# Kernel optimization log

Measured on AMD Instinct MI355X. Metric: run time of the kernel, lower is better.

The kernel has to match this reference:

```python
"""One inference step (DEPTH layers) of a hybrid decoder: parallel dilated sliding-window attention (ALiBi) and RWKV-7 time mixing on a shared RMS-normalised input, merged by per-channel sigmoid gates, followed by a squared-ReLU MLP and a final RMSNorm.

Inputs:
  x_prompt (BATCH, SEQ, D_MODEL), x_sample (DEC_BATCH, DEC_SEQ, D_MODEL)
  cache_kv_w128  (DEPTH, DEC_BATCH, min(128, PAST_LEN),  2, HG, HEAD_DIM)   last window rows of k/v, group (128,1)
  cache_kv_w512  (DEPTH, DEC_BATCH, min(512, PAST_LEN),  2, HG, HEAD_DIM)   group (512,4)
  cache_kv_w2048 (DEPTH, DEC_BATCH, min(2048, PAST_LEN), 2, HG, HEAD_DIM)   group (2048,16)
  state_wkv   (DEPTH, DEC_BATCH, RWKV_HEADS, RWKV_N, RWKV_N)  RWKV-7 matrix state S[v, k]
  state_shift (DEPTH, DEC_BATCH, SHIFT_WIDTH)  previous token's projected RWKV columns (token shift)
  then the weights.
Returns the tuple
  (y_prompt (BATCH,SEQ,D), y_sample (DEC_BATCH,DEC_SEQ,D),
   kv128_p (DEPTH,BATCH,min(128,SEQ),2,HG,HEAD_DIM), kv512_p (..min(512,SEQ)..), kv2048_p (..min(2048,SEQ)..),
   wkv_p (DEPTH,BATCH,RWKV_HEADS,RWKV_N,RWKV_N), shift_p (DEPTH,BATCH,SHIFT_WIDTH),
   kv128_s (DEPTH,DEC_BATCH,DEC_SEQ,2,HG,HEAD_DIM), kv512_s, kv2048_s (same shape),
   wkv_s (DEPTH,DEC_BATCH,RWKV_HEADS,RWKV_N,RWKV_N), shift_s (DEPTH,DEC_BATCH,SHIFT_WIDTH)).
kv*_p are the last window rows the prompt leaves behind; kv*_s are the DEC_SEQ new rows to append to each window buffer.
"""
import jax, jax.numpy as jnp
from jax import lax

D_MODEL = 1024
BATCH = 8
SEQ = 2048
DEPTH = 1
DEC_BATCH = 32
DEC_SEQ = 1
PAST_LEN = 16384

HEAD_DIM = 64
ATTN_GROUPS = ((128, 1), (512, 4), (2048, 16))
N_GROUPS = 3
HG = 4
N_ATTN_HEADS = N_GROUPS * HG
ATTN_WIDTH = N_ATTN_HEADS * HEAD_DIM
ATTN_OUT_WIDTH = HG * HEAD_DIM
BAND = 128
RWKV_N = 64
RWKV_WIDTH = D_MODEL // 2
RWKV_HEADS = RWKV_WIDTH // RWKV_N
DECAY_LORA = 64
AAA_LORA = 64
GATE_LORA = 128
SHIFT_WIDTH = 3 * RWKV_WIDTH + DECAY_LORA + AAA_LORA + GATE_LORA
D_FF = 4 * D_MODEL
IN_WIDTH = 3 * ATTN_WIDTH + SHIFT_WIDTH + 2 * D_MODEL
NORM_EPS = 1e-6
GN_EPS = 64e-5
NEG_INF = -1e30


def rms_norm(x, g):
    xf = x.astype(jnp.float32)
    y = xf * lax.rsqrt(jnp.mean(xf * xf, axis=-1, keepdims=True) + NORM_EPS)
    return (y * g.astype(jnp.float32)).astype(x.dtype)


def alibi_slopes():
    h = jnp.arange(1, N_ATTN_HEADS + 1, dtype=jnp.float32)
    return jnp.exp2(-8.0 * h / N_ATTN_HEADS)


def dilated_attn_prompt(q, k, v, dil, slopes):
    """q,k,v (B,S,H,Dh). Query t reads t, t-dil, ..., t-BAND*dil (>=0). Residue classes mod dil
    are gathered by stride, then a banded block pattern (current + previous 128-block) is used.
    Returns out (B,S,H,Dh) f32 and log-sum-exp (B,S,H) f32."""
    B, S, H, Dh = q.shape
    f32 = jnp.float32
    span = dil * BAND
    Sp = -(-S // span) * span
    L = Sp // dil
    nb = L // BAND

    def to_blocks(t):
        t = jnp.pad(t.astype(f32), ((0, 0), (0, Sp - S), (0, 0), (0, 0)))
        t = t.reshape(B, L, dil, H, Dh).transpose(0, 2, 1, 3, 4)
        return t.reshape(B, dil, nb, BAND, H, Dh)

    def with_prev(t):
        prev = jnp.concatenate([jnp.zeros_like(t[:, :, :1]), t[:, :, :-1]], axis=2)
        return jnp.concatenate([prev, t], axis=3)

    qb, kb, vb = to_blocks(q), to_blocks(k), to_blocks(v)
    k2, v2 = with_prev(kb), with_prev(vb)
    s = jnp.einsum('brnqhd,brnkhd->brnhqk', qb, k2) * (HEAD_DIM ** -0.5)
    qi = jnp.arange(BAND)[:, None]
    kj = jnp.arange(2 * BAND)[None, :]
    delta = BAND + qi - kj
    band = (delta >= 0) & (delta <= BAND)
    valid = band[None] & ((jnp.arange(nb)[:, None, None] > 0) | (kj[None] >= BAND))
    bias = -slopes[:, None, None] * (delta * dil).astype(f32)[None]
    s = jnp.where(valid[None, None, :, None], s + bias, NEG_INF)
    lse = jax.nn.logsumexp(s, axis=-1)
    p = jnp.exp(s - lse[..., None])
    o = jnp.einsum('brnhqk,brnkhd->brnqhd', p, v2)
    o = o.reshape(B, dil, L, H, Dh).transpose(0, 2, 1, 3, 4).reshape(B, Sp, H, Dh)[:, :S]
    lse = lse.transpose(0, 1, 2, 4, 3).reshape(B, dil, L, H).transpose(0, 2, 1, 3).reshape(B, Sp, H)[:, :S]
    return o, lse


def dilated_attn_sample(q, k_new, v_new, kv_buf, dil, slopes):
    """q,k_new,v_new (B,T,H,Dh); kv_buf (B,Lb,2,H,Dh) holds positions PAST_LEN-Lb..PAST_LEN-1.
    Keys at strides of dil gathered from [buffer ; new rows]."""
    B, T, H, Dh = q.shape
    f32 = jnp.float32
    Lb = kv_buf.shape[1]
    k_all = jnp.concatenate([kv_buf[:, :, 0].astype(f32), k_new.astype(f32)], axis=1)
    v_all = jnp.concatenate([kv_buf[:, :, 1].astype(f32), v_new.astype(f32)], axis=1)
    m = jnp.arange(BAND + 1)
    idx = Lb + jnp.arange(T)[:, None] - dil * m[None, :]
    valid = idx >= 0
    idx = jnp.maximum(idx, 0)
    kg = k_all[:, idx]
    vg = v_all[:, idx]
    s = jnp.einsum('bthd,btmhd->bthm', q.astype(f32), kg) * (HEAD_DIM ** -0.5)
    s = s - slopes[None, None, :, None] * (m * dil).astype(f32)[None, None, None, :]
    s = jnp.where(valid[None, :, None, :], s, NEG_INF)
    lse = jax.nn.logsumexp(s, axis=-1)
    p = jnp.exp(s - lse[..., None])
    o = jnp.einsum('bthm,btmhd->bthd', p, vg)
    return o, lse


def wkv_scan(r, decay, k, v, a_vec, b_vec, S0):
    """Per-token RWKV-7 recurrence. Inputs (B,T,H,N) f32, S0 (B,H,N,N) indexed [v, k].
    S_t = S_{t-1} diag(w_t) + (S_{t-1} a_t) b_t^T + v_t k_t^T ;  y_t = S_t r_t."""
    def step(S, inp):
        r_t, w_t, k_t, v_t, a_t, b_t = inp
        sa = jnp.einsum('bhvk,bhk->bhv', S, a_t)
        S = S * w_t[:, :, None, :] + sa[..., None] * b_t[:, :, None, :] + v_t[..., None] * k_t[:, :, None, :]
        y = jnp.einsum('bhvk,bhk->bhv', S, r_t)
        return S, y
    xs = tuple(t.transpose(1, 0, 2, 3) for t in (r, decay, k, v, a_vec, b_vec))
    S, ys = lax.scan(step, S0.astype(jnp.float32), xs)
    return ys.transpose(1, 0, 2, 3), S


def rwkv_mix(zb, S0, w):
    """zb (B,T,SHIFT_WIDTH): token-shifted RWKV columns of the combined projection."""
    B, T, _ = zb.shape
    H, N, R = RWKV_HEADS, RWKV_N, RWKV_WIDTH
    zf = zb.astype(jnp.float32)
    r, k, v, zw, za, zg = jnp.split(zf, [R, 2 * R, 3 * R, 3 * R + DECAY_LORA, 3 * R + DECAY_LORA + AAA_LORA], axis=-1)
    w_log = -jax.nn.softplus(-(w['w0'] + jnp.tanh(zw) @ w['w_lora_up'])) - 0.5
    decay = jnp.exp(-jnp.exp(w_log))
    a = jax.nn.sigmoid(w['a0'] + za @ w['a_lora_up'])
    g = jax.nn.sigmoid(zg) @ w['g_lora_up']
    kk = (k * w['k_k']).reshape(B, T, H, N)
    kk = kk / jnp.maximum(jnp.sqrt(jnp.sum(kk * kk, axis=-1, keepdims=True)), 1e-12)
    k = k * (1.0 + (a - 1.0) * w['k_a'])
    hd = lambda t: t.reshape(B, T, H, N)
    r_h, k_h, v_h, a_h, d_h = hd(r), hd(k), hd(v), hd(a), hd(decay)
    y, S = wkv_scan(r_h, d_h, k_h, v_h, -kk, kk * a_h, S0)
    mu = jnp.mean(y, axis=-1, keepdims=True)
    var = jnp.mean(jnp.square(y - mu), axis=-1, keepdims=True)
    yn = ((y - mu) * lax.rsqrt(var + GN_EPS)).reshape(B, T, R) * w['gn_g'] + w['gn_b']
    bonus = (jnp.sum(r_h * k_h * w['r_k'], axis=-1, keepdims=True) * v_h).reshape(B, T, R)
    return ((yn + bonus) * g).astype(zb.dtype), S


def block(x, kv_bufs, S0, shift_prev, w):
    """One trunk layer. kv_bufs None -> prompt (fresh sequences); else tuple of window buffers."""
    B, T, _ = x.shape
    h = rms_norm(x, w['norm1_g'])
    z = h @ w['w_in']
    za, zb, zg = jnp.split(z, [3 * ATTN_WIDTH, 3 * ATTN_WIDTH + SHIFT_WIDTH], axis=-1)
    q, k, v = [t.reshape(B, T, N_ATTN_HEADS, HEAD_DIM) for t in jnp.split(za, 3, axis=-1)]
    slopes = alibi_slopes()
    outs, lses, kv_new = [], [], []
    for gi, (win, dil) in enumerate(ATTN_GROUPS):
        sl = slice(gi * HG, (gi + 1) * HG)
        qg, kg, vg = q[:, :, sl], k[:, :, sl], v[:, :, sl]
        if kv_bufs is None:
            o, l = dilated_attn_prompt(qg, kg, vg, dil, slopes[sl])
            rows = min(win, T)
            kv_new.append(jnp.stack([kg[:, T - rows:], vg[:, T - rows:]], axis=2))
        else:
            o, l = dilated_attn_sample(qg, kg, vg, kv_bufs[gi], dil, slopes[sl])
            kv_new.append(jnp.stack([kg, vg], axis=2))
        outs.append(o)
        lses.append(l)
    wts = jax.nn.softmax(jnp.stack(lses), axis=0)
    attn = jnp.sum(wts[..., None] * jnp.stack(outs), axis=0).reshape(B, T, ATTN_OUT_WIDTH).astype(x.dtype)
    z_prev = jnp.concatenate([shift_prev[:, None].astype(zb.dtype), zb[:, :-1]], axis=1)
    zb_mix = zb + (z_prev - zb) * w['mu_shift']
    rwkv, S = rwkv_mix(zb_mix, S0, w)
    gate = jax.nn.sigmoid((zg + w['b_gate']).astype(jnp.float32))
    gate_a, gate_b = gate[..., :D_MODEL], gate[..., D_MODEL:]
    merged = gate_a * (attn @ w['w_proj_a']) + gate_b * (rwkv @ w['w_proj_b'])
    x = x + merged.astype(x.dtype) @ w['w_out']
    hm = rms_norm(x, w['norm2_g'])
    x = x + jnp.square(jax.nn.relu(hm @ w['w_up'])) @ w['w_down']
    return x, kv_new[0], kv_new[1], kv_new[2], S, zb[:, -1]


def setup_inputs(seed: int = 0) -> dict:
    key = jax.random.key(seed)
    ks = list(jax.random.split(key, 40))
    f32 = jnp.float32

    def nrm(i, shape, scale):
        return scale * jax.random.normal(ks[i], shape, f32)

    def unif(i, shape, lo, hi):
        return jax.random.uniform(ks[i], shape, f32, lo, hi)

    Dd = DEPTH
    buf = lambda win: min(win, PAST_LEN)
    return {
        "x_prompt": nrm(0, (BATCH, SEQ, D_MODEL), 1.0),
        "x_sample": nrm(1, (DEC_BATCH, DEC_SEQ, D_MODEL), 1.0),
        "cache_kv_w128": nrm(2, (Dd, DEC_BATCH, buf(128), 2, HG, HEAD_DIM), 1.0),
        "cache_kv_w512": nrm(3, (Dd, DEC_BATCH, buf(512), 2, HG, HEAD_DIM), 1.0),
        "cache_kv_w2048": nrm(4, (Dd, DEC_BATCH, buf(2048), 2, HG, HEAD_DIM), 1.0),
        "state_wkv": nrm(5, (Dd, DEC_BATCH, RWKV_HEADS, RWKV_N, RWKV_N), 0.3),
        "state_shift": nrm(6, (Dd, DEC_BATCH, SHIFT_WIDTH), 1.0),
        "norm1_g": 1.0 + nrm(7, (Dd, D_MODEL), 0.05),
        "w_in": nrm(8, (Dd, D_MODEL, IN_WIDTH), D_MODEL ** -0.5),
        "b_gate": nrm(9, (Dd, 2 * D_MODEL), 0.1),
        "mu_shift": unif(10, (Dd, SHIFT_WIDTH), 0.0, 1.0),
        "w0": unif(11, (Dd, RWKV_WIDTH), -6.0, -0.5),
        "w_lora_up": nrm(12, (Dd, DECAY_LORA, RWKV_WIDTH), DECAY_LORA ** -0.5),
        "a0": nrm(13, (Dd, RWKV_WIDTH), 0.5),
        "a_lora_up": nrm(14, (Dd, AAA_LORA, RWKV_WIDTH), AAA_LORA ** -0.5),
        "g_lora_up": nrm(15, (Dd, GATE_LORA, RWKV_WIDTH), GATE_LORA ** -0.5),
        "k_k": 0.85 + nrm(16, (Dd, RWKV_WIDTH), 0.05),
        "k_a": 1.0 + nrm(17, (Dd, RWKV_WIDTH), 0.05),
        "r_k": nrm(18, (Dd, RWKV_HEADS, RWKV_N), 0.3),
        "gn_g": 1.0 + nrm(19, (Dd, RWKV_WIDTH), 0.05),
        "gn_b": nrm(20, (Dd, RWKV_WIDTH), 0.02),
        "w_proj_a": nrm(21, (Dd, ATTN_OUT_WIDTH, D_MODEL), ATTN_OUT_WIDTH ** -0.5),
        "w_proj_b": nrm(22, (Dd, RWKV_WIDTH, D_MODEL), RWKV_WIDTH ** -0.5),
        "w_out": nrm(23, (Dd, D_MODEL, D_MODEL), D_MODEL ** -0.5),
        "norm2_g": 1.0 + nrm(24, (Dd, D_MODEL), 0.05),
        "w_up": nrm(25, (Dd, D_MODEL, D_FF), D_MODEL ** -0.5),
        "w_down": nrm(26, (Dd, D_FF, D_MODEL), D_FF ** -0.5),
        "normf_g": 1.0 + nrm(27, (D_MODEL,), 0.05),
    }


def reference(x_prompt, x_sample, cache_kv_w128, cache_kv_w512, cache_kv_w2048, state_wkv, state_shift,
              norm1_g, w_in, b_gate, mu_shift, w0, w_lora_up, a0, a_lora_up, g_lora_up, k_k, k_a, r_k,
              gn_g, gn_b, w_proj_a, w_proj_b, w_out, norm2_g, w_up, w_down, normf_g):
    B = x_prompt.shape[0]
    xp, xs = x_prompt, x_sample
    per_p, per_s = [], []
    for l in range(DEPTH):
        w = dict(norm1_g=norm1_g[l], w_in=w_in[l], b_gate=b_gate[l], mu_shift=mu_shift[l], w0=w0[l],
                 w_lora_up=w_lora_up[l], a0=a0[l], a_lora_up=a_lora_up[l], g_lora_up=g_lora_up[l],
                 k_k=k_k[l], k_a=k_a[l], r_k=r_k[l], gn_g=gn_g[l], gn_b=gn_b[l], w_proj_a=w_proj_a[l],
                 w_proj_b=w_proj_b[l], w_out=w_out[l], norm2_g=norm2_g[l], w_up=w_up[l], w_down=w_down[l])
        S0p = jnp.zeros((B, RWKV_HEADS, RWKV_N, RWKV_N), jnp.float32)
        sh0p = jnp.zeros((B, SHIFT_WIDTH), xp.dtype)
        out_p = block(xp, None, S0p, sh0p, w)
        xp = out_p[0]
        per_p.append(out_p[1:])
        out_s = block(xs, (cache_kv_w128[l], cache_kv_w512[l], cache_kv_w2048[l]), state_wkv[l], state_shift[l], w)
        xs = out_s[0]
        per_s.append(out_s[1:])
    y_prompt = rms_norm(xp, normf_g)
    y_sample = rms_norm(xs, normf_g)
    kv128_p = jnp.stack([e[0] for e in per_p])
    kv512_p = jnp.stack([e[1] for e in per_p])
    kv2048_p = jnp.stack([e[2] for e in per_p])
    wkv_p = jnp.stack([e[3] for e in per_p])
    shift_p = jnp.stack([e[4] for e in per_p])
    kv128_s = jnp.stack([e[0] for e in per_s])
    kv512_s = jnp.stack([e[1] for e in per_s])
    kv2048_s = jnp.stack([e[2] for e in per_s])
    wkv_s = jnp.stack([e[3] for e in per_s])
    shift_s = jnp.stack([e[4] for e in per_s])
    return (y_prompt, y_sample, kv128_p, kv512_p, kv2048_p, wkv_p, shift_p, kv128_s, kv512_s, kv2048_s, wkv_s, shift_s)
```

## Files before the change

kernel.hip:

```cpp
#include <hip/hip_runtime.h>
#include <hip/hip_cooperative_groups.h>
#include <cstdio>
#include <cstdint>
namespace cg = cooperative_groups;
namespace pg8 {
#define PG8_LAS __attribute__((address_space(3)))
typedef unsigned short bf16_t;
typedef short bf16x8 __attribute__((ext_vector_type(8)));
typedef float f32x4 __attribute__((ext_vector_type(4)));
typedef unsigned u32x4 __attribute__((ext_vector_type(4)));
constexpr int BM = 256, BK = 64, HALF = 128, HTB = HALF * BK * 2  , STAGE_BYTES = 8 * HTB, NXCD = 8, WGM = 8;

__host__ __device__ __forceinline__ int lds_byte(int r, int c) { const int st = (r >> 4) * 2 + (c >> 5), rr = r & 15, cc = c & 31, ob = rr * 64 + cc * 2; return st * 1024 + (ob ^ (((ob >> 9) & 1) << 5)); }
__host__ __device__ __forceinline__ void stage_rc(int b, int& R, int& C) { const int st = b / 1024, sb = b % 1024, swz = sb ^ (((sb >> 9) & 1) << 5); R = (st >> 1) * 16 + swz / 64; C = (st & 1) * 32 + (swz % 64) / 2; }
__host__ __device__ __forceinline__ int perm32(int rho) { const int n = rho >> 4, i = rho & 15; return 8 * (i >> 2) + 4 * n + (i & 3); }

struct Unit { int pm, pn; };
struct Gemm { const bf16_t* A; const bf16_t* Bt; int M, N, K; };

struct StaticOrder {
    int nM, nN, nwg, G, c;
    __host__ __device__ void init(int M, int N, int G_, int c_) { nM = M / BM; nN = N / BM; nwg = nM * nN; G = G_; c = c_; }
    __host__ __device__ bool next(int i, Unit& u) const {
        const long L = (long)i * G + c; if (L >= nwg) return false;
        int wgid = (int)L; { const int q = nwg / NXCD, r = nwg % NXCD, xcd = wgid % NXCD, off = wgid / NXCD; wgid = (xcd < r ? xcd * (q + 1) : r * (q + 1) + (xcd - r) * q) + off; }
        const int nig = WGM * nN, gid = wgid / nig, fm = gid * WGM, gsz = (nM - fm) < WGM ? (nM - fm) : WGM;
        u.pm = fm + ((wgid % nig) % gsz); u.pn = (wgid % nig) / gsz; return true;
    }
    __device__ __forceinline__ void a_ready(const Unit&) const {}
    __device__ __forceinline__ void done(const Unit&) const {}
};

__device__ __forceinline__ unsigned cvt_pk_bf16(float lo, float hi) { unsigned r; asm volatile("v_cvt_pk_bf16_f32 %0, %1, %2" : "=v"(r) : "v"(lo), "v"(hi)); return r; }
template <class Epi, class Sched, bool ALIGN_EPI = false, bool SP2 = false>
__device__ __forceinline__ void gemm_phase(PG8_LAS unsigned char* lds, const Gemm g, const Sched& S, const Epi& E) {
    const int tid = threadIdx.x, wid = __builtin_amdgcn_readfirstlane(tid >> 6), lane = tid & 63, wr = wid >> 2, wc = wid & 3, fr = lane & 15, fq = lane >> 4;
    const int K = g.K, nt = K / BK;
    unsigned voffA[2], voffB[2];
#pragma unroll
    for (int i = 0; i < 2; ++i) { int R, C; stage_rc(tid * 16 + i * 8192, R, C); const int Rb = Epi::PERM ? ((R & ~31) + perm32(R & 31)) : R;
        voffA[i] = (unsigned)(R * K + C) * 2u; voffB[i] = (unsigned)(Rb * K + C) * 2u; }
    const size_t kstep = (size_t)(BK * 2);
    const size_t hstep = (size_t)HALF * K * 2;
    const size_t tstep = 2 * hstep;
    const unsigned ldsw = (unsigned)wid * 1024u;
    const int aoff = lds_byte(wr * 64 + fr, fq * 8), boff = lds_byte(wc * 32 + fr, fq * 8);
#define PG8_SA(b, h) (((b) * 2 + (h)) * HTB)
#define PG8_SB(b, h) ((4 + (b) * 2 + (h)) * HTB)
#define PG8_STAGE(bufoff, gbase, voff) do { _Pragma("unroll") for (int _i = 0; _i < 2; ++_i) \
        __builtin_amdgcn_global_load_lds((const unsigned*)((const char*)(gbase) + (voff)[_i]), (PG8_LAS unsigned*)(lds + (bufoff) + ldsw + _i * 8192), 16, 0, 0); } while (0)
#define PG8_LDA(dst, b, h) do { _Pragma("unroll") for (int m = 0; m < 4; ++m) _Pragma("unroll") for (int k = 0; k < 2; ++k) dst[m][k] = *(const PG8_LAS bf16x8*)(lds + PG8_SA(b, h) + aoff + m * 2048 + k * 1024); } while (0)
#define PG8_LDB(dst, b, h) do { _Pragma("unroll") for (int n = 0; n < 2; ++n) _Pragma("unroll") for (int k = 0; k < 2; ++k) dst[n][k] = *(const PG8_LAS bf16x8*)(lds + PG8_SB(b, h) + boff + n * 2048 + k * 1024); } while (0)
#define PG8_MMA(ai, bj, At, Bt) do { __builtin_amdgcn_s_setprio(1); _Pragma("unroll") for (int m = 0; m < 4; ++m) _Pragma("unroll") for (int n = 0; n < 2; ++n) _Pragma("unroll") for (int k = 0; k < 2; ++k) \
        acc[ai][bj][m][n] = __builtin_amdgcn_mfma_f32_16x16x32_bf16(Bt[n][k], At[m][k], acc[ai][bj][m][n], 0, 0, 0); __builtin_amdgcn_s_setprio(0); } while (0)
#define PG8_WAIT_V(n) asm volatile("s_waitcnt vmcnt(" #n ")" ::: "memory")
#define PG8_WAIT_L(n) asm volatile("s_waitcnt lgkmcnt(" #n ")" ::: "memory")
#define PG8_BAR __builtin_amdgcn_s_barrier()
#define PG8_SCHED __builtin_amdgcn_sched_barrier(0)
    Unit cur, nxt; int ui = 0;
    if (!S.next(0, cur)) return;
    f32x4 acc[2][2][4][2];
#pragma unroll
    for (int a = 0; a < 2; ++a)
#pragma unroll
        for (int b = 0; b < 2; ++b)
#pragma unroll
            for (int m = 0; m < 4; ++m)
#pragma unroll
                for (int n = 0; n < 2; ++n) acc[a][b][m][n] = (f32x4){0.f, 0.f, 0.f, 0.f};
    bf16x8 At[4][2], B0[2][2], B1[2][2];
    const char* cA = (const char*)g.A + (size_t)cur.pm * tstep; const char* cB = (const char*)g.Bt + (size_t)cur.pn * tstep;
    S.a_ready(cur);
    if constexpr (SP2) {
        PG8_STAGE(PG8_SB(0, 0), cB, voffB); PG8_STAGE(PG8_SB(0, 1), cB + hstep, voffB); PG8_STAGE(PG8_SA(0, 0), cA, voffA); PG8_STAGE(PG8_SA(0, 1), cA + hstep, voffA);
        if (wr == 1) PG8_BAR;
        PG8_WAIT_V(2); PG8_BAR;
        PG8_STAGE(PG8_SB(1, 0), cB + kstep, voffB); PG8_STAGE(PG8_SA(1, 0), cA + kstep, voffA); PG8_STAGE(PG8_SB(1, 1), cB + hstep + kstep, voffB);
        PG8_WAIT_V(6); PG8_BAR;
    } else {
        PG8_STAGE(PG8_SB(0, 0), cB, voffB); PG8_STAGE(PG8_SA(0, 0), cA, voffA); PG8_STAGE(PG8_SB(0, 1), cB + hstep, voffB); PG8_STAGE(PG8_SA(0, 1), cA + hstep, voffA);
        if (wr == 1) PG8_BAR;
        PG8_WAIT_V(4); PG8_BAR;
        PG8_STAGE(PG8_SB(1, 0), cB + kstep, voffB); PG8_STAGE(PG8_SA(1, 0), cA + kstep, voffA); PG8_STAGE(PG8_SB(1, 1), cB + hstep + kstep, voffB);
        PG8_WAIT_V(6); PG8_BAR;
    }
    for (;;) {
        const bool has_next = S.next(ui + 1, nxt);
        const char* nA = has_next ? (const char*)g.A + (size_t)nxt.pm * tstep : cA; const char* nB = has_next ? (const char*)g.Bt + (size_t)nxt.pn * tstep : cB;
        for (int t = 0; t < nt; t += 2) {
            const bool last = (t == nt - 2);
            const char* a1 = cA + (size_t)(t + 1) * kstep;
            const char* a2 = last ? nA : cA + (size_t)(t + 2) * kstep; const char* b2 = last ? nB : cB + (size_t)(t + 2) * kstep;
            const char* a3 = a2 + kstep; const char* b3 = b2 + kstep;
            if (last && has_next) S.a_ready(nxt);
            if constexpr (SP2) {
            PG8_LDB(B0, 0, 0); PG8_LDB(B1, 0, 1); PG8_SCHED; PG8_LDA(At, 0, 0); PG8_STAGE(PG8_SA(1, 1), a1 + hstep, voffA);
            PG8_WAIT_V(8); PG8_WAIT_L(0); PG8_BAR; PG8_MMA(0, 0, At, B0); PG8_MMA(0, 1, At, B1); PG8_BAR; PG8_SCHED;
            PG8_LDA(At, 0, 1); PG8_STAGE(PG8_SB(0, 0), b2, voffB); PG8_STAGE(PG8_SB(0, 1), b2 + hstep, voffB); PG8_STAGE(PG8_SA(0, 0), a2, voffA);
            PG8_WAIT_V(8); PG8_WAIT_L(0); PG8_BAR; PG8_MMA(1, 0, At, B0); PG8_MMA(1, 1, At, B1); PG8_BAR; PG8_SCHED;
            PG8_LDB(B0, 1, 0); PG8_LDB(B1, 1, 1); PG8_SCHED; PG8_LDA(At, 1, 0); PG8_STAGE(PG8_SA(0, 1), a2 + hstep, voffA);
            PG8_WAIT_V(8); PG8_WAIT_L(0); PG8_BAR; PG8_MMA(0, 0, At, B0); PG8_MMA(0, 1, At, B1); PG8_BAR; PG8_SCHED;
            PG8_LDA(At, 1, 1); PG8_STAGE(PG8_SB(1, 0), b3, voffB); PG8_STAGE(PG8_SB(1, 1), b3 + hstep, voffB); PG8_STAGE(PG8_SA(1, 0), a3, voffA);
            PG8_WAIT_V(8); PG8_WAIT_L(0); PG8_BAR; PG8_MMA(1, 0, At, B0); PG8_MMA(1, 1, At, B1); PG8_BAR; PG8_SCHED;
            } else {
            PG8_LDB(B0, 0, 0); PG8_SCHED; PG8_LDA(At, 0, 0); PG8_STAGE(PG8_SA(1, 1), a1 + hstep, voffA);
            PG8_WAIT_L(8); PG8_BAR; PG8_WAIT_L(0); PG8_MMA(0, 0, At, B0); PG8_BAR; PG8_SCHED;
            PG8_LDB(B1, 0, 1); PG8_STAGE(PG8_SB(0, 0), b2, voffB);
            PG8_BAR; PG8_WAIT_L(0); PG8_MMA(0, 1, At, B1); PG8_BAR;
            PG8_LDA(At, 0, 1); PG8_STAGE(PG8_SA(0, 0), a2, voffA);
            PG8_BAR; PG8_WAIT_L(0); PG8_MMA(1, 0, At, B0); PG8_BAR; PG8_SCHED;
            PG8_STAGE(PG8_SB(0, 1), b2 + hstep, voffB);
            PG8_WAIT_V(6); PG8_BAR; PG8_MMA(1, 1, At, B1); PG8_BAR;
            PG8_LDB(B0, 1, 0); PG8_SCHED; PG8_LDA(At, 1, 0); PG8_STAGE(PG8_SA(0, 1), a2 + hstep, voffA);
            PG8_WAIT_L(8); PG8_BAR; PG8_WAIT_L(0); PG8_MMA(0, 0, At, B0); PG8_BAR; PG8_SCHED;
            PG8_LDB(B1, 1, 1); PG8_STAGE(PG8_SB(1, 0), b3, voffB);
            PG8_BAR; PG8_WAIT_L(0); PG8_MMA(0, 1, At, B1); PG8_BAR;
            PG8_LDA(At, 1, 1); PG8_STAGE(PG8_SA(1, 0), a3, voffA);
            PG8_BAR; PG8_WAIT_L(0); PG8_MMA(1, 0, At, B0); PG8_BAR; PG8_SCHED;
            PG8_STAGE(PG8_SB(1, 1), b3 + hstep, voffB);
            PG8_WAIT_V(6); PG8_BAR; PG8_MMA(1, 1, At, B1); PG8_BAR;
            }
        }
        if constexpr (ALIGN_EPI) { if (wr == 0) PG8_BAR; }
        if constexpr (!Epi::AFTER_DRAIN) { E(acc, cur, wr, wc, fr, fq); S.done(cur); }
        if (!has_next) break;
#pragma unroll
        for (int a = 0; a < 2; ++a)
#pragma unroll
            for (int b = 0; b < 2; ++b)
#pragma unroll
                for (int m = 0; m < 4; ++m)
#pragma unroll
                    for (int n = 0; n < 2; ++n) acc[a][b][m][n] = (f32x4){0.f, 0.f, 0.f, 0.f};
        cur = nxt; cA = nA; cB = nB; ++ui;
        if constexpr (ALIGN_EPI) { if (wr == 1) PG8_BAR; }
    }
    PG8_WAIT_V(0);
    if constexpr (!ALIGN_EPI) { if (wr == 0) PG8_BAR; }
    PG8_BAR;
    if constexpr (Epi::AFTER_DRAIN) { E.fused(acc, cur, wr, wc, fr, fq, lds, wid, lane); S.done(cur); }
#undef PG8_SA
#undef PG8_SB
#undef PG8_STAGE
#undef PG8_LDA
#undef PG8_LDB
#undef PG8_MMA
#undef PG8_WAIT_V
#undef PG8_WAIT_L
#undef PG8_BAR
#undef PG8_SCHED
}
}

#ifndef MK_USE_CG
#define MK_USE_CG 1
#endif
namespace mk {
using pg8::bf16_t; using pg8::bf16x8; using pg8::f32x4; using pg8::u32x4; using pg8::Unit; using pg8::cvt_pk_bf16;
typedef unsigned u32x2 __attribute__((ext_vector_type(2)));
typedef float f32x16 __attribute__((ext_vector_type(16)));
#define LAS __attribute__((address_space(3)))

constexpr int T_ = 2048, NB_ = 8, M_ = NB_ * T_, MS_ = 32, D_ = 1024, NIN_ = 6144, FF_ = 4096;
constexpr int QKVW = 2304, ZBW = 1792, GTW = 2048;
constexpr float NORM_EPS = 1e-6f, GN_EPS = 64e-5f;
constexpr size_t O_Y = 0, O_YS = O_Y + (size_t)M_ * D_, O_KV128P = O_YS + (size_t)MS_ * D_, O_KV512P = O_KV128P + (size_t)NB_ * 128 * 512,
                 O_KV2048P = O_KV512P + (size_t)NB_ * 512 * 512, O_WKVP = O_KV2048P + (size_t)NB_ * 2048 * 512, O_SHIFTP = O_WKVP + (size_t)NB_ * 8 * 4096,
                 O_KV128S = O_SHIFTP + (size_t)NB_ * ZBW, O_KV512S = O_KV128S + (size_t)MS_ * 512, O_KV2048S = O_KV512S + (size_t)MS_ * 512,
                 O_WKVS = O_KV2048S + (size_t)MS_ * 512, O_SHIFTS = O_WKVS + (size_t)MS_ * 8 * 4096, O_END = O_SHIFTS + (size_t)MS_ * ZBW;
constexpr size_t MiB = 1u << 20, KiB = 1u << 10;
constexpr size_t WS_CTL = 0, CTL_ZERO_BYTES = 1 * MiB;
constexpr size_t CTL_SS1 = 64 * KiB, CTL_SS1S = 128 * KiB, CTL_SS2 = 192 * KiB, CTL_SS2S = 256 * KiB, CTL_BAR = 512 * KiB;
constexpr size_t WS_WIN = 2 * MiB, WS_WA = 14 * MiB, WS_WB = 14 * MiB + 512 * KiB, WS_WO = 16 * MiB, WS_WUP = 18 * MiB, WS_WDN = 26 * MiB;
constexpr size_t WS_WL = 34 * MiB, WS_AL = WS_WL + 64 * KiB, WS_GL = WS_WL + 128 * KiB;
constexpr size_t WS_SMALL = 35 * MiB;
constexpr size_t SM_H1S = 0, SM_ZS = 64 * KiB, SM_ATTS = 832 * KiB, SM_RWS = 848 * KiB, SM_MGS = 880 * KiB, SM_X1GS = 944 * KiB, SM_US = 1024 * KiB;
constexpr size_t WS_H1 = 38 * MiB, WS_QKV = 70 * MiB, WS_ZB = 142 * MiB, WS_U = 70 * MiB, WS_GATE = 198 * MiB, WS_OG = 262 * MiB, WS_LSE = 286 * MiB,
                 WS_Y = 287 * MiB, WS_G = 319 * MiB, WS_BON = 351 * MiB, WS_TMP = 287 * MiB, WS_REC = 383 * MiB, WS_ATT = 383 * MiB, WS_RW = 391 * MiB, WS_MG = 407 * MiB, WS_END = 481 * MiB;
constexpr int RING_BYTES = 131072, MISC_OFF = RING_BYTES + 320, LDS_BYTES = 147456;

__device__ __forceinline__ float bf2f(unsigned short h) { return __builtin_bit_cast(float, (unsigned)h << 16); }
__device__ __forceinline__ unsigned f2bf(float f) { unsigned u = __builtin_bit_cast(unsigned, f); return (u + 0x7fffu + ((u >> 16) & 1u)) >> 16; }
__device__ __forceinline__ unsigned pk2(float lo, float hi) { return f2bf(lo) | (f2bf(hi) << 16); }
__device__ __forceinline__ float sigm(float x) { return 1.f / (1.f + __expf(-x)); }
__device__ __forceinline__ void store8bf(bf16_t* p, f32x4 v0, f32x4 v1) { u32x4 w; w.x = cvt_pk_bf16(v0[0], v0[1]); w.y = cvt_pk_bf16(v0[2], v0[3]); w.z = cvt_pk_bf16(v1[0], v1[1]); w.w = cvt_pk_bf16(v1[2], v1[3]); *(u32x4*)p = w; }
__device__ __forceinline__ void store4bf(bf16_t* p, f32x4 v) { u32x2 w; w.x = cvt_pk_bf16(v[0], v[1]); w.y = cvt_pk_bf16(v[2], v[3]); *(u32x2*)p = w; }
__device__ __forceinline__ f32x4 load4bf(const bf16_t* p) { const u32x2 w = *(const u32x2*)p; f32x4 r; r[0] = __builtin_bit_cast(float, w.x << 16); r[1] = __builtin_bit_cast(float, w.x & 0xffff0000u); r[2] = __builtin_bit_cast(float, w.y << 16); r[3] = __builtin_bit_cast(float, w.y & 0xffff0000u); return r; }
template <int CTRL> __device__ __forceinline__ float dppf(float v) { return __builtin_bit_cast(float, __builtin_amdgcn_update_dpp(0, __builtin_bit_cast(int, v), CTRL, 0xF, 0xF, true)); }
__device__ __forceinline__ float red16(float v) { v += dppf<0xB1>(v); v += dppf<0x4E>(v); v += dppf<0x141>(v); v += dppf<0x140>(v); return v; }
__device__ __forceinline__ float red8(float v) { v += dppf<0xB1>(v); v += dppf<0x4E>(v); v += dppf<0x141>(v); return v; }
__device__ __forceinline__ float wave_sum(float v) {
#pragma unroll
    for (int o = 1; o < 64; o <<= 1) v += __shfl_xor(v, o);
    return v;
}
__device__ __forceinline__ float wave_max(float v) {
#pragma unroll
    for (int o = 1; o < 64; o <<= 1) v = fmaxf(v, __shfl_xor(v, o));
    return v;
}

#define XB_TMO      128
#define XB_XCNT(j)  (256  + 64 * (j))
#define XB_XSUB(j)  (1280 + 64 * (j))
#define XB_XGEN(j)  (2304 + 64 * (j))
#define XB_TOP      3328
#define XB_TOPGEN   3392
#define XCD_BAR_WORDS 3456
#define XB_SPIN_CAP (1u << 18)

__device__ __forceinline__ unsigned xb_ld(unsigned* p)              { return __hip_atomic_load(p, __ATOMIC_RELAXED, __HIP_MEMORY_SCOPE_AGENT); }
__device__ __forceinline__ unsigned xb_add(unsigned* p, unsigned v) { return __hip_atomic_fetch_add(p, v, __ATOMIC_RELAXED, __HIP_MEMORY_SCOPE_AGENT); }
__device__ __forceinline__ unsigned xb_xcc_id() { return (unsigned)__builtin_amdgcn_s_getreg((3 << 11) | 20) & 0xFu; }
#define XB_SPIN(cond, bar) do { unsigned _sp = 0; while (cond) { __builtin_amdgcn_s_sleep(1); \
    if ((++_sp & 255u) == 0u) { if (xb_ld(&(bar)[XB_TMO])) break; if (_sp > XB_SPIN_CAP) { atomicAdd(&(bar)[XB_TMO], 1u); break; } } } } while (0)

struct XcdBarrier {
    unsigned* bar; unsigned x;
    volatile LAS unsigned* st;
};

__device__ __forceinline__ XcdBarrier xcd_barrier_post(unsigned* bar, volatile LAS unsigned* st) {
    XcdBarrier b; b.bar = bar; b.x = xb_xcc_id(); b.st = st;
    if (threadIdx.x == 0) (void)xb_add(&bar[XB_XCNT(b.x)], 1u);
    return b;
}
__device__ __forceinline__ void xcd_barrier_complete(unsigned* bar, unsigned x, unsigned& nloc, unsigned& nx) {
    const unsigned G = gridDim.x * gridDim.y * gridDim.z;
    unsigned sum, cnt, mine, sp = 0u;
    for (;;) {
        sum = 0u; cnt = 0u; mine = 0u;
#pragma unroll
        for (unsigned j = 0; j < 16; ++j) { const unsigned c = xb_ld(&bar[XB_XCNT(j)]); sum += c; cnt += (c > 0u) ? 1u : 0u; mine = (j == x) ? c : mine; }
        if (sum == G) break;
        __builtin_amdgcn_s_sleep(1);
        if ((++sp & 255u) == 0u) { if (xb_ld(&bar[XB_TMO])) break; if (sp > XB_SPIN_CAP) { atomicAdd(&bar[XB_TMO], 1u); break; } }
    }
    nloc = mine > 0u ? mine : 1u; nx = cnt > 0u ? cnt : 1u;
}

__device__ __forceinline__ void xcd_barrier(const XcdBarrier& b) {
    asm volatile("s_waitcnt vmcnt(0)" ::: "memory");
    __syncthreads();
    if (threadIdx.x == 0) {
        unsigned* bar = b.bar;
        __builtin_amdgcn_s_waitcnt(0);
        unsigned nloc = b.st[0], nx = b.st[1];
        if (nloc == 0u) { xcd_barrier_complete(bar, b.x, nloc, nx); b.st[0] = nloc; b.st[1] = nx; }
        const unsigned old = xb_add(&bar[XB_XSUB(b.x)], 1u);
        const unsigned gen = old / nloc;
        if (old + 1u == (gen + 1u) * nloc) {
            __builtin_amdgcn_fence(__ATOMIC_RELEASE, "agent");
            asm volatile("s_waitcnt vmcnt(0)" ::: "memory");
            const unsigned og = xb_add(&bar[XB_TOP], 1u);
            const unsigned tg = og / nx;
            if (og + 1u == (tg + 1u) * nx) xb_add(&bar[XB_TOPGEN], 1u);
            else XB_SPIN(xb_ld(&bar[XB_TOPGEN]) == tg, bar);
            __builtin_amdgcn_fence(__ATOMIC_ACQUIRE, "agent");
            xb_add(&bar[XB_XGEN(b.x)], 1u);
            asm volatile("s_waitcnt vmcnt(0)" ::: "memory");
        } else {
            XB_SPIN(xb_ld(&bar[XB_XGEN(b.x)]) == gen, bar);
            __builtin_amdgcn_fence(__ATOMIC_ACQUIRE, "agent");
            asm volatile("s_waitcnt vmcnt(0)" ::: "memory");
        }
    }
    __syncthreads();
}

struct EpiZ {
    static constexpr bool PERM = true, AFTER_DRAIN = false;
    bf16_t* QKV; bf16_t* ZB; bf16_t* GATE; const float* b_gate; float* out;
    __device__ __forceinline__ void operator()(const f32x4 (&acc)[2][2][4][2], const Unit& u, int wr, int wc, int fr, int fq) const {
        const int pn = u.pn;
#pragma unroll
        for (int ai = 0; ai < 2; ++ai)
#pragma unroll
            for (int m = 0; m < 4; ++m) {
                const int row = u.pm * 256 + ai * 128 + wr * 64 + m * 16 + fr; const int b = row >> 11, t = row & 2047;
#pragma unroll
                for (int bj = 0; bj < 2; ++bj) {
                    const int col = pn * 256 + bj * 128 + wc * 32 + 8 * fq;
                    const f32x4 v0 = acc[ai][bj][m][0], v1 = acc[ai][bj][m][1];
                    if (pn < 9) {
                        store8bf(QKV + (size_t)row * QKVW + col, v0, v1);
                        if (col >= 768) {
                            const int kvsel = col >= 1536 ? 1 : 0; const int cc = col - 768 - kvsel * 768; const int head = cc >> 6, g = head >> 2, hs = head & 3, d = cc & 63;
                            const int rows_g = 128 << (2 * g); const int j = t - (T_ - rows_g);
                            if (j >= 0) { float* dst = out + (g == 0 ? O_KV128P : (g == 1 ? O_KV512P : O_KV2048P)) + ((size_t)(b * rows_g + j) * 2 + kvsel) * 256 + hs * 64 + d; *(f32x4*)dst = v0; *(f32x4*)(dst + 4) = v1; }
                        }
                    } else if (pn < 16) {
                        const int c = col - QKVW; store8bf(ZB + (size_t)row * ZBW + c, v0, v1);
                        if (t == T_ - 1) { float* dst = out + O_SHIFTP + (size_t)b * ZBW + c; *(f32x4*)dst = v0; *(f32x4*)(dst + 4) = v1; }
                    } else {
                        const int c = col - 4096; const f32x4 b0 = *(const f32x4*)(b_gate + c), b1 = *(const f32x4*)(b_gate + c + 4); f32x4 g0, g1;
#pragma unroll
                        for (int e = 0; e < 4; ++e) { g0[e] = sigm(v0[e] + b0[e]); g1[e] = sigm(v1[e] + b1[e]); }
                        store8bf(GATE + (size_t)row * GTW + c, g0, g1);
                    }
                }
            }
    }
};
struct EpiPA {
    static constexpr bool PERM = false, AFTER_DRAIN = false;
    const bf16_t* GATE; float* TMP;
    __device__ __forceinline__ void operator()(const f32x4 (&acc)[2][2][4][2], const Unit& u, int wr, int wc, int fr, int fq) const {
#pragma unroll
        for (int ai = 0; ai < 2; ++ai)
#pragma unroll
            for (int m = 0; m < 4; ++m) { const int row = u.pm * 256 + ai * 128 + wr * 64 + m * 16 + fr;
#pragma unroll
                for (int bj = 0; bj < 2; ++bj)
#pragma unroll
                    for (int n = 0; n < 2; ++n) { const int col = u.pn * 256 + bj * 128 + wc * 32 + 16 * n + 4 * fq;
                        const f32x4 ga = load4bf(GATE + (size_t)row * GTW + col); *(f32x4*)(TMP + (size_t)row * D_ + col) = ga * acc[ai][bj][m][n]; }
                asm volatile("" ::: "memory"); }
    }
};
struct EpiPB {
    static constexpr bool PERM = false, AFTER_DRAIN = false;
    const bf16_t* GATE; const float* TMP; bf16_t* MG;
    __device__ __forceinline__ void operator()(const f32x4 (&acc)[2][2][4][2], const Unit& u, int wr, int wc, int fr, int fq) const {
#pragma unroll
        for (int ai = 0; ai < 2; ++ai)
#pragma unroll
            for (int m = 0; m < 4; ++m) { const int row = u.pm * 256 + ai * 128 + wr * 64 + m * 16 + fr;
#pragma unroll
                for (int bj = 0; bj < 2; ++bj)
#pragma unroll
                    for (int n = 0; n < 2; ++n) { const int col = u.pn * 256 + bj * 128 + wc * 32 + 16 * n + 4 * fq;
                        const f32x4 gb = load4bf(GATE + (size_t)row * GTW + D_ + col); const f32x4 t = *(const f32x4*)(TMP + (size_t)row * D_ + col);
                        store4bf(MG + (size_t)row * D_ + col, t + gb * acc[ai][bj][m][n]); }
                asm volatile("" ::: "memory"); }
    }
};
template <bool WRITE_XG> struct EpiRes {
    static constexpr bool PERM = false, AFTER_DRAIN = false;
    const float* xin; float* xo; bf16_t* XG; const float* g; float* SS;
    __device__ __forceinline__ void operator()(const f32x4 (&acc)[2][2][4][2], const Unit& u, int wr, int wc, int fr, int fq) const {
#pragma unroll
        for (int ai = 0; ai < 2; ++ai)
#pragma unroll
            for (int m = 0; m < 4; ++m) { const int row = u.pm * 256 + ai * 128 + wr * 64 + m * 16 + fr; float ss = 0.f;
#pragma unroll
                for (int bj = 0; bj < 2; ++bj)
#pragma unroll
                    for (int n = 0; n < 2; ++n) { const int col = u.pn * 256 + bj * 128 + wc * 32 + 16 * n + 4 * fq;
                        const f32x4 x1 = *(const f32x4*)(xin + (size_t)row * D_ + col) + acc[ai][bj][m][n];
                        *(f32x4*)(xo + (size_t)row * D_ + col) = x1; ss += (x1[0] * x1[0] + x1[1] * x1[1]) + (x1[2] * x1[2] + x1[3] * x1[3]);
                        if (WRITE_XG) { const f32x4 gg = *(const f32x4*)(g + col); store4bf(XG + (size_t)row * D_ + col, x1 * gg); } }
                ss += __shfl_xor(ss, 16); ss += __shfl_xor(ss, 32);
                if (fq == 0) atomicAdd(SS + row, ss);
                asm volatile("" ::: "memory"); }
    }
};
struct EpiUp {
    static constexpr bool PERM = true, AFTER_DRAIN = false;
    const float* SS; bf16_t* U;
    __device__ __forceinline__ void operator()(const f32x4 (&acc)[2][2][4][2], const Unit& u, int wr, int wc, int fr, int fq) const {
#pragma unroll
        for (int ai = 0; ai < 2; ++ai)
#pragma unroll
            for (int m = 0; m < 4; ++m) { const int row = u.pm * 256 + ai * 128 + wr * 64 + m * 16 + fr; const float rs = rsqrtf(SS[row] * (1.f / D_) + NORM_EPS);
#pragma unroll
                for (int bj = 0; bj < 2; ++bj) { const int col = u.pn * 256 + bj * 128 + wc * 32 + 8 * fq; f32x4 v0 = acc[ai][bj][m][0] * rs, v1 = acc[ai][bj][m][1] * rs;
#pragma unroll
                    for (int e = 0; e < 4; ++e) { const float a = fmaxf(v0[e], 0.f), b = fmaxf(v1[e], 0.f); v0[e] = a * a; v1[e] = b * b; }
                    store8bf(U + (size_t)row * FF_ + col, v0, v1); } }
    }
};

struct SP { float* ZS; const float* b_gate; float* out; const float* xs; const float* g2; bf16_t* MGS; bf16_t* X1GS; bf16_t* US; float* SS1S; float* SS2S; };
template <int MODE> __device__ __forceinline__ void sample_gemm(LAS unsigned char* lds, const bf16_t* A1, int K1, const bf16_t* B1, const bf16_t* A2, int K2, const bf16_t* B2, int N, const SP p) {
    const int tid = threadIdx.x, wid = tid >> 6, lane = tid & 63, r = lane & 31, hh = lane >> 5;
    LAS float* P = (LAS float*)lds;
    for (int tile = blockIdx.x; tile < N / 32; tile += gridDim.x) {
        const int n0 = tile * 32;
        f32x16 acc1, acc2;
#pragma unroll
        for (int i = 0; i < 16; ++i) { acc1[i] = 0.f; acc2[i] = 0.f; }
        { const int kw = K1 / 8; const bf16_t* ap = A1 + (size_t)r * K1 + wid * kw + 8 * hh; const bf16_t* bp = B1 + (size_t)(n0 + r) * K1 + wid * kw + 8 * hh;
#pragma unroll 4
          for (int k = 0; k < kw; k += 16) { const bf16x8 a = *(const bf16x8*)(ap + k), b = *(const bf16x8*)(bp + k); acc1 = __builtin_amdgcn_mfma_f32_32x32x16_bf16(a, b, acc1, 0, 0, 0); } }
        if (K2 > 0) { const int kw = K2 / 8; const bf16_t* ap = A2 + (size_t)r * K2 + wid * kw + 8 * hh; const bf16_t* bp = B2 + (size_t)(n0 + r) * K2 + wid * kw + 8 * hh;
#pragma unroll 4
          for (int k = 0; k < kw; k += 16) { const bf16x8 a = *(const bf16x8*)(ap + k), b = *(const bf16x8*)(bp + k); acc2 = __builtin_amdgcn_mfma_f32_32x32x16_bf16(a, b, acc2, 0, 0, 0); } }
#pragma unroll
        for (int reg = 0; reg < 16; ++reg) { const int row = (reg & 3) + 8 * (reg >> 2) + 4 * hh; P[wid * 1024 + row * 32 + r] = acc1[reg]; if (K2 > 0) P[8192 + wid * 1024 + row * 32 + r] = acc2[reg]; }
        __syncthreads();
        const int row = tid >> 4, c2 = (tid & 15) * 2, col = n0 + c2;
        float s1a = 0.f, s1b = 0.f, s2a = 0.f, s2b = 0.f;
#pragma unroll
        for (int w = 0; w < 8; ++w) { s1a += P[w * 1024 + row * 32 + c2]; s1b += P[w * 1024 + row * 32 + c2 + 1]; if (K2 > 0) { s2a += P[8192 + w * 1024 + row * 32 + c2]; s2b += P[8192 + w * 1024 + row * 32 + c2 + 1]; } }
        if (MODE == 0) {
            p.ZS[(size_t)row * NIN_ + col] = s1a; p.ZS[(size_t)row * NIN_ + col + 1] = s1b;
            if (col >= 768 && col < QKVW) { const int kvsel = col >= 1536 ? 1 : 0; const int cc = col - 768 - kvsel * 768; const int head = cc >> 6, g = head >> 2, hs = head & 3, d = cc & 63;
                float* dst = p.out + (g == 0 ? O_KV128S : (g == 1 ? O_KV512S : O_KV2048S)) + ((size_t)row * 2 + kvsel) * 256 + hs * 64 + d; dst[0] = s1a; dst[1] = s1b; }
            else if (col >= QKVW && col < 4096) { float* dst = p.out + O_SHIFTS + (size_t)row * ZBW + (col - QKVW); dst[0] = s1a; dst[1] = s1b; }
        } else if (MODE == 1) {
            const float* zg = p.ZS + (size_t)row * NIN_ + 4096;
            const float ga0 = sigm(zg[col] + p.b_gate[col]), ga1 = sigm(zg[col + 1] + p.b_gate[col + 1]), gb0 = sigm(zg[D_ + col] + p.b_gate[D_ + col]), gb1 = sigm(zg[D_ + col + 1] + p.b_gate[D_ + col + 1]);
            *(unsigned*)(p.MGS + (size_t)row * D_ + col) = pk2(ga0 * s1a + gb0 * s2a, ga1 * s1b + gb1 * s2b);
        } else if (MODE == 2 || MODE == 4) {
            const float* xin = (MODE == 2) ? p.xs : (p.out + O_YS); float* xo = p.out + O_YS;
            const float x0 = xin[(size_t)row * D_ + col] + s1a, x1 = xin[(size_t)row * D_ + col + 1] + s1b;
            xo[(size_t)row * D_ + col] = x0; xo[(size_t)row * D_ + col + 1] = x1;
            if (MODE == 2) *(unsigned*)(p.X1GS + (size_t)row * D_ + col) = pk2(x0 * p.g2[col], x1 * p.g2[col + 1]);
            float ss = x0 * x0 + x1 * x1; ss = red16(ss);
            if ((tid & 15) == 0) atomicAdd((MODE == 2 ? p.SS1S : p.SS2S) + row, ss);
        } else if (MODE == 3) {
            const float rs = rsqrtf(p.SS1S[row] * (1.f / D_) + NORM_EPS); const float a = fmaxf(rs * s1a, 0.f), b = fmaxf(rs * s1b, 0.f);
            *(unsigned*)(p.US + (size_t)row * FF_ + col) = pk2(a * a, b * b);
        }
        __syncthreads();
    }
}

__device__ __forceinline__ void p0_transpose_item(const float* W, int K, int N, bf16_t* WT, LAS float* scr, int item, int lane) {
    const int nblk = N / 32, kb = item / nblk, nb = item % nblk, k0 = 64 * kb, n0 = 32 * nb;
#pragma unroll 8
    for (int i = 0; i < 32; ++i) { const int kk = 2 * i + (lane >> 5); scr[kk * 33 + (lane & 31)] = W[(size_t)(k0 + kk) * N + n0 + (lane & 31)]; }
    asm volatile("s_waitcnt lgkmcnt(0)" ::: "memory");
    const int c = lane & 7;
#pragma unroll
    for (int j = 0; j < 4; ++j) { const int n = (lane >> 3) + 8 * j; const LAS float* s = scr + (8 * c) * 33 + n;
        u32x4 o; o.x = pk2(s[0 * 33], s[1 * 33]); o.y = pk2(s[2 * 33], s[3 * 33]); o.z = pk2(s[4 * 33], s[5 * 33]); o.w = pk2(s[6 * 33], s[7 * 33]);
        *(u32x4*)(WT + (size_t)(n0 + n) * K + k0 + 8 * c) = o; }
    asm volatile("s_waitcnt lgkmcnt(0)" ::: "memory");
}
__device__ __forceinline__ void rms_row_to_bf16(const float* xrow, const float* g, bf16_t* orow, int lane) {
    f32x4 v[4]; float s = 0.f;
#pragma unroll
    for (int j = 0; j < 4; ++j) { v[j] = *((const f32x4*)xrow + lane + 64 * j); s += (v[j][0] * v[j][0] + v[j][1] * v[j][1]) + (v[j][2] * v[j][2] + v[j][3] * v[j][3]); }
    const float rs = rsqrtf(wave_sum(s) * (1.f / D_) + NORM_EPS);
#pragma unroll
    for (int j = 0; j < 4; ++j) { const f32x4 gg = *((const f32x4*)g + lane + 64 * j); store4bf(orow + 4 * (lane + 64 * j), v[j] * rs * gg); }
}

constexpr int AT_KS = 0, AT_VT = 36864, AT_PS = 72704;
__device__ __forceinline__ void attn_unit(LAS unsigned char* lds, int item, const bf16_t* QKV, bf16_t* OG, float* LSE) {
    const int tid = threadIdx.x, wid = tid >> 6, lane = tid & 63, fr = lane & 15, fq = lane >> 4;
    const int blk = item & 15, hs = (item >> 4) & 3, g = (item >> 6) % 3, b = item / 192;
    const int dsh = 2 * g, dil = 1 << dsh, nbk = 16 >> dsh, r = blk / nbk, n = blk % nbk, h = g * 4 + hs;
    const float slope = exp2f(-8.0f * (float)(h + 1) / 12.0f);
    const bf16_t* base = QKV + (size_t)b * T_ * QKVW;
    LAS unsigned char* Ks = lds + AT_KS; LAS unsigned char* Vt = lds + AT_VT; LAS unsigned char* Ps = lds + AT_PS + wid * (16 * 336);
#pragma unroll
    for (int i = 0; i < 4; ++i) { const int c = tid + 512 * i, row = c >> 3, part = c & 7; const int e = (n - 1) * 128 + row;
        u32x4 v = (u32x4){0u, 0u, 0u, 0u}; if (e >= 0) v = *(const u32x4*)(base + (size_t)((e << dsh) + r) * QKVW + 768 + h * 64 + part * 8);
        *(LAS u32x4*)(Ks + row * 144 + part * 16) = v; }
#pragma unroll
    for (int i = 0; i < 4; ++i) { const int key = tid & 255, part = (tid >> 8) + 2 * i; const int e = (n - 1) * 128 + key;
        u32x4 v = (u32x4){0u, 0u, 0u, 0u}; if (e >= 0) v = *(const u32x4*)(base + (size_t)((e << dsh) + r) * QKVW + 1536 + h * 64 + part * 8);
        LAS unsigned short* dst = (LAS unsigned short*)(Vt + (part * 8) * 560 + key * 2);
        dst[0 * 280] = (unsigned short)(v.x & 0xffff); dst[1 * 280] = (unsigned short)(v.x >> 16); dst[2 * 280] = (unsigned short)(v.y & 0xffff); dst[3 * 280] = (unsigned short)(v.y >> 16);
        dst[4 * 280] = (unsigned short)(v.z & 0xffff); dst[5 * 280] = (unsigned short)(v.z >> 16); dst[6 * 280] = (unsigned short)(v.w & 0xffff); dst[7 * 280] = (unsigned short)(v.w >> 16); }
    for (int idx = tid; idx < 64 * 12; idx += 512) { const int d = idx / 12, k2 = idx % 12; *(LAS unsigned*)(Vt + d * 560 + (256 + 2 * k2) * 2) = 0u; }
    const int qi = 16 * wid + fr; const int tq = ((n * 128 + qi) << dsh) + r;
    const bf16x8 qa0 = *(const bf16x8*)(base + (size_t)tq * QKVW + h * 64 + 8 * fq), qa1 = *(const bf16x8*)(base + (size_t)tq * QKVW + h * 64 + 32 + 8 * fq);
    __syncthreads();
    f32x4 s[10];
    float mx[4] = {-3.0e38f, -3.0e38f, -3.0e38f, -3.0e38f};
#pragma unroll
    for (int jt = 0; jt < 10; ++jt) {
        const int jtile = wid + jt; f32x4 a = (f32x4){0.f, 0.f, 0.f, 0.f};
        if (jtile < 16) {
            const bf16x8 k0 = *(const LAS bf16x8*)(Ks + (jtile * 16 + fr) * 144 + fq * 16), k1 = *(const LAS bf16x8*)(Ks + (jtile * 16 + fr) * 144 + 64 + fq * 16);
            a = __builtin_amdgcn_mfma_f32_16x16x32_bf16(qa0, k0, a, 0, 0, 0); a = __builtin_amdgcn_mfma_f32_16x16x32_bf16(qa1, k1, a, 0, 0, 0);
        }
        const int j = jtile * 16 + fr;
#pragma unroll
        for (int e = 0; e < 4; ++e) { const int i = 16 * wid + 4 * fq + e; const int delta = 128 + i - j;
            const bool valid = (jtile < 16) && (delta >= 0) && (delta <= 128) && (n > 0 || j >= 128);
            const float sc = valid ? (a[e] * 0.125f - slope * (float)(delta << dsh)) : -1.0e30f; a[e] = sc; mx[e] = fmaxf(mx[e], sc); }
        s[jt] = a;
    }
    float lsum[4];
#pragma unroll
    for (int e = 0; e < 4; ++e) { float m = mx[e]; m = fmaxf(m, __shfl_xor(m, 1)); m = fmaxf(m, __shfl_xor(m, 2)); m = fmaxf(m, __shfl_xor(m, 4)); m = fmaxf(m, __shfl_xor(m, 8)); mx[e] = m; lsum[e] = 0.f; }
#pragma unroll
    for (int jt = 0; jt < 10; ++jt)
#pragma unroll
        for (int e = 0; e < 4; ++e) { const float p = __expf(s[jt][e] - mx[e]); lsum[e] += p; *(LAS unsigned short*)(Ps + (4 * fq + e) * 336 + (jt * 16 + fr) * 2) = (unsigned short)f2bf(p); }
#pragma unroll
    for (int e = 0; e < 4; ++e) { float l = lsum[e]; l += __shfl_xor(l, 1); l += __shfl_xor(l, 2); l += __shfl_xor(l, 4); l += __shfl_xor(l, 8); lsum[e] = l; }
    asm volatile("s_waitcnt lgkmcnt(0)" ::: "memory");
    f32x4 o[4];
#pragma unroll
    for (int nt = 0; nt < 4; ++nt) o[nt] = (f32x4){0.f, 0.f, 0.f, 0.f};
#pragma unroll
    for (int ks = 0; ks < 5; ++ks) {
        const bf16x8 pa = *(const LAS bf16x8*)(Ps + fr * 336 + (32 * ks + 8 * fq) * 2);
#pragma unroll
        for (int nt = 0; nt < 4; ++nt) { const bf16x8 vb = *(const LAS bf16x8*)(Vt + (nt * 16 + fr) * 560 + (16 * wid + 32 * ks + 8 * fq) * 2); o[nt] = __builtin_amdgcn_mfma_f32_16x16x32_bf16(pa, vb, o[nt], 0, 0, 0); }
    }
#pragma unroll
    for (int e = 0; e < 4; ++e) { const int i = 16 * wid + 4 * fq + e; const int t = ((n * 128 + i) << dsh) + r; const size_t row = (size_t)b * T_ + t; const float inv = 1.f / lsum[e];
#pragma unroll
        for (int nt = 0; nt < 4; ++nt) OG[row * 768 + h * 64 + nt * 16 + fr] = (bf16_t)f2bf(o[nt][e] * inv);
        if (fr == 0) LSE[row * 12 + h] = mx[e] + __logf(lsum[e]); }
    __syncthreads();
}

__device__ __forceinline__ void sample_attn(LAS unsigned char* lds, int b, const float* ZS, const float* c128, const float* c512, const float* c2048, bf16_t* ATTS) {
    const int tid = threadIdx.x, wid = tid >> 6, lane = tid & 63;
    LAS float* qs = (LAS float*)lds;
    LAS float* sc = qs + 256;
    LAS float* og = sc + 4 * 132;
    LAS float* ls = og + 768;
    LAS float* lsm = ls + 12;
    const float* z = ZS + (size_t)b * NIN_;
    for (int g = 0; g < 3; ++g) {
        const int dsh = 2 * g, Lb = 128 << dsh; const float* cache = g == 0 ? c128 : (g == 1 ? c512 : c2048);
        const float* cb = cache + (size_t)b * Lb * 512;
        if (tid < 256) qs[tid] = z[g * 256 + tid];
        __syncthreads();
        { const int hs = tid >> 7, mi = tid & 127, m = mi + 1; const float slope = exp2f(-8.0f * (float)(g * 4 + hs + 1) / 12.0f);
          const float* kr = cb + (size_t)(Lb - (m << dsh)) * 512 + hs * 64; float d = 0.f;
#pragma unroll
          for (int i = 0; i < 16; ++i) { const f32x4 kv = *(const f32x4*)(kr + 4 * i); const f32x4 qv = *(const LAS f32x4*)(qs + hs * 64 + 4 * i); d += (kv[0] * qv[0] + kv[1] * qv[1]) + (kv[2] * qv[2] + kv[3] * qv[3]); }
          sc[hs * 132 + m] = d * 0.125f - slope * (float)(m << dsh);
          if (mi == 0) { const float* kn = z + 768 + (g * 4 + hs) * 64; float d0 = 0.f; for (int i = 0; i < 64; ++i) d0 += kn[i] * qs[hs * 64 + i]; sc[hs * 132] = d0 * 0.125f; } }
        __syncthreads();
        if (wid < 4) { const int hs = wid; float v0 = sc[hs * 132 + lane], v1 = sc[hs * 132 + 64 + lane], v2 = lane == 0 ? sc[hs * 132 + 128] : -3.0e38f;
            const float mxx = wave_max(fmaxf(fmaxf(v0, v1), v2)); const float p0 = __expf(v0 - mxx), p1 = __expf(v1 - mxx), p2 = lane == 0 ? __expf(v2 - mxx) : 0.f;
            const float l = wave_sum(p0 + p1 + p2); sc[hs * 132 + lane] = p0; sc[hs * 132 + 64 + lane] = p1; if (lane == 0) { sc[hs * 132 + 128] = p2; ls[g * 4 + hs] = mxx + __logf(l); lsm[hs] = l; } }
        __syncthreads();
        { const int hs = tid >> 7, d = (tid >> 1) & 63, half = tid & 1; float acc = 0.f;
          const int m0 = half ? 65 : 0, m1 = half ? 129 : 65;
          for (int m = m0; m < m1; ++m) { const float vv = (m == 0) ? z[1536 + (g * 4 + hs) * 64 + d] : cb[(size_t)(Lb - (m << dsh)) * 512 + 256 + hs * 64 + d]; acc += sc[hs * 132 + m] * vv; }
          acc += __shfl_xor(acc, 1);
          if (half == 0) og[(g * 4 + hs) * 64 + d] = acc / lsm[hs]; }
        __syncthreads();
    }
    if (tid < 256) { const int hs = tid >> 6, d = tid & 63; const float l0 = ls[hs], l1 = ls[4 + hs], l2 = ls[8 + hs]; const float mm = fmaxf(l0, fmaxf(l1, l2));
        const float w0 = __expf(l0 - mm), w1 = __expf(l1 - mm), w2 = __expf(l2 - mm); const float inv = 1.f / (w0 + w1 + w2);
        ATTS[(size_t)b * 256 + tid] = (bf16_t)f2bf((w0 * og[hs * 64 + d] + w1 * og[(4 + hs) * 64 + d] + w2 * og[(8 + hs) * 64 + d]) * inv); }
    __syncthreads();
}

struct RwW { const float *mu, *w0, *a0, *k_k, *k_a, *r_k, *gn_g, *gn_b, *wl, *al, *gl; };
__device__ __forceinline__ float decay_of(float w0c, float wl) { const float x = -(w0c + wl); const float sp = fmaxf(x, 0.f) + log1pf(__expf(-fabsf(x))); return __expf(-__expf(-sp - 0.5f)); }

__device__ __forceinline__ void sample_rwkv(LAS unsigned char* lds, int item, const float* ZS, const float* state_wkv, const float* state_shift, const RwW w, float* out, bf16_t* RWS) {
    const int tid = threadIdx.x, wid = tid >> 6, lane = tid & 63; const int b = item >> 3, h = item & 7;
    LAS float* xr = (LAS float*)lds; LAS float* xk = xr + 64; LAS float* xv = xk + 64; LAS float* lw = xv + 64; LAS float* la = lw + 64; LAS float* lg = la + 64;
    LAS float* pw = lg + 128; LAS float* pa = pw + 64; LAS float* pg = pa + 64;
    LAS float* sR = pg + 64; LAS float* sW = sR + 64; LAS float* sK = sW + 64; LAS float* sV = sK + 64; LAS float* sA = sV + 64; LAS float* sB = sA + 64; LAS float* sG = sB + 64; LAS float* sY = sG + 64; LAS float* sC = sY + 64;
    const float* zb = ZS + (size_t)b * NIN_ + QKVW; const float* pv = state_shift + (size_t)b * ZBW;
    if (tid < 448) { int col; if (tid < 192) col = (tid >> 6) * 512 + h * 64 + (tid & 63); else col = 1536 + (tid - 192);
        const float cur = zb[col], prv = pv[col]; const float mx = cur + (prv - cur) * w.mu[col];
        if (tid < 64) xr[tid] = mx; else if (tid < 128) xk[tid - 64] = mx; else if (tid < 192) xv[tid - 128] = mx; else if (tid < 256) lw[tid - 192] = tanhf(mx); else if (tid < 320) la[tid - 256] = mx; else lg[tid - 320] = sigm(mx); }
    __syncthreads();
    if (tid < 192) { const int which = tid >> 6, nn = tid & 63, c = h * 64 + nn; float acc = 0.f;
        if (which == 0) { for (int j = 0; j < 64; ++j) acc += lw[j] * w.wl[j * 512 + c]; pw[nn] = acc; }
        else if (which == 1) { for (int j = 0; j < 64; ++j) acc += la[j] * w.al[j * 512 + c]; pa[nn] = acc; }
        else { for (int j = 0; j < 128; ++j) acc += lg[j] * w.gl[j * 512 + c]; pg[nn] = acc; } }
    __syncthreads();
    if (wid == 0) { const int c = h * 64 + lane; const float r = xr[lane], k = xk[lane], v = xv[lane];
        const float dec = decay_of(w.w0[c], pw[lane]); const float a = sigm(w.a0[c] + pa[lane]);
        const float kkr = k * w.k_k[c]; const float nrm = fmaxf(sqrtf(wave_sum(kkr * kkr)), 1e-12f); const float kk = kkr / nrm;
        const float kp = k * (1.f + (a - 1.f) * w.k_a[c]); const float cs = wave_sum(r * kp * w.r_k[c]);
        sR[lane] = r; sW[lane] = dec; sK[lane] = kp; sV[lane] = v; sA[lane] = -kk; sB[lane] = kk * a; sG[lane] = pg[lane]; if (lane == 0) sC[0] = cs; }
    __syncthreads();
    { const int row = tid >> 3, kq = tid & 7; const float* S0 = state_wkv + ((size_t)(b * 8 + h) * 64 + row) * 64 + 8 * kq; float s[8];
      const f32x4 s0 = *(const f32x4*)S0, s1 = *(const f32x4*)(S0 + 4); s[0] = s0[0]; s[1] = s0[1]; s[2] = s0[2]; s[3] = s0[3]; s[4] = s1[0]; s[5] = s1[1]; s[6] = s1[2]; s[7] = s1[3];
      float dot = 0.f;
#pragma unroll
      for (int i = 0; i < 8; ++i) dot += s[i] * sA[8 * kq + i];
      const float sa = red8(dot); const float vv = sV[row]; float yp = 0.f;
#pragma unroll
      for (int i = 0; i < 8; ++i) { s[i] = s[i] * sW[8 * kq + i] + sa * sB[8 * kq + i] + vv * sK[8 * kq + i]; yp += s[i] * sR[8 * kq + i]; }
      const float y = red8(yp); float* So = out + O_WKVS + ((size_t)(b * 8 + h) * 64 + row) * 64 + 8 * kq;
      *(f32x4*)So = (f32x4){s[0], s[1], s[2], s[3]}; *(f32x4*)(So + 4) = (f32x4){s[4], s[5], s[6], s[7]};
      if (kq == 0) sY[row] = y; }
    __syncthreads();
    if (wid == 0) { const int c = h * 64 + lane; const float y = sY[lane]; const float mu = wave_sum(y) * (1.f / 64.f); const float dv = y - mu; const float var = wave_sum(dv * dv) * (1.f / 64.f);
        const float yn = dv * rsqrtf(var + GN_EPS) * w.gn_g[c] + w.gn_b[c]; RWS[(size_t)b * 512 + c] = (bf16_t)f2bf((yn + sC[0] * sV[lane]) * sG[lane]); }
    __syncthreads();
}

constexpr int RC_P = 0, RC_P2 = 2048, RC_Q = 4096, RC_Q2 = 5120, RC_BK = 6144, RC_VT = 10240, RC_DC = 12288, RC_BYTES = 12544;
constexpr int PS = 68;
constexpr int PR_XR = 0, PR_XK = 8704, PR_XV = 17408, PR_PW = 26112, PR_PA = 34816, PR_PG = 43520, PR_LW = 52224, PR_LA = 56832, PR_LG = 61440, PR_GM = 70144, PR_TM = 80384, PR_PP = 82944, PR_QQ = 91648;
__device__ __forceinline__ void prep_item(LAS unsigned char* lds, int item, const bf16_t* ZB, const RwW w, const bf16_t* WlT, const bf16_t* AlT, const bf16_t* GlT, float* G, float* BON, unsigned char* REC) {
    const int tid = threadIdx.x, wid = tid >> 6, lane = tid & 63, fr = lane & 15, fq = lane >> 4;
    const int bh = item >> 6, c32 = item & 63, b = bh >> 3, h = bh & 7, t0 = c32 * 32;
    LAS float* XR = (LAS float*)(lds + PR_XR); LAS float* XK = (LAS float*)(lds + PR_XK); LAS float* XV = (LAS float*)(lds + PR_XV);
    LAS float* PW = (LAS float*)(lds + PR_PW); LAS float* PA = (LAS float*)(lds + PR_PA); LAS float* PG = (LAS float*)(lds + PR_PG);
    LAS unsigned char* LW = lds + PR_LW; LAS unsigned char* LA = lds + PR_LA; LAS unsigned char* LG = lds + PR_LG;
    LAS float* GM = (LAS float*)(lds + PR_GM); LAS float* TM = (LAS float*)(lds + PR_TM); LAS float* PP = (LAS float*)(lds + PR_PP); LAS float* QQ = (LAS float*)(lds + PR_QQ);
    const int ttile = wid >> 2, ntile = wid & 3; const int ncol = h * 64 + ntile * 16 + fr;
    const int tt = tid >> 4, q = tid & 15, c0 = h * 64 + 4 * q;
    { const int t = t0 + tt; const bf16_t* cur = ZB + ((size_t)b * T_ + t) * ZBW; const bf16_t* prv = cur - ZBW; const bool hp = t > 0;
      const f32x4 z4 = (f32x4){0.f, 0.f, 0.f, 0.f};
      f32x4 cr = load4bf(cur + c0), ck = load4bf(cur + 512 + c0), cv = load4bf(cur + 1024 + c0), cw = load4bf(cur + 1536 + 4 * q), ca = load4bf(cur + 1600 + 4 * q), cg0 = load4bf(cur + 1664 + 8 * q), cg1 = load4bf(cur + 1668 + 8 * q);
      f32x4 pr = hp ? load4bf(prv + c0) : z4, pk = hp ? load4bf(prv + 512 + c0) : z4, pv = hp ? load4bf(prv + 1024 + c0) : z4, pw = hp ? load4bf(prv + 1536 + 4 * q) : z4, pa = hp ? load4bf(prv + 1600 + 4 * q) : z4,
            pg0 = hp ? load4bf(prv + 1664 + 8 * q) : z4, pg1 = hp ? load4bf(prv + 1668 + 8 * q) : z4;
      const f32x4 mu_r = *(const f32x4*)(w.mu + c0), mu_k = *(const f32x4*)(w.mu + 512 + c0), mu_v = *(const f32x4*)(w.mu + 1024 + c0);
      const f32x4 mu_w = *(const f32x4*)(w.mu + 1536 + 4 * q), mu_a = *(const f32x4*)(w.mu + 1600 + 4 * q), mu_g0 = *(const f32x4*)(w.mu + 1664 + 8 * q), mu_g1 = *(const f32x4*)(w.mu + 1668 + 8 * q);
      cr = cr + (pr - cr) * mu_r; ck = ck + (pk - ck) * mu_k; cv = cv + (pv - cv) * mu_v; cw = cw + (pw - cw) * mu_w; ca = ca + (pa - ca) * mu_a; cg0 = cg0 + (pg0 - cg0) * mu_g0; cg1 = cg1 + (pg1 - cg1) * mu_g1;
      *(LAS f32x4*)(XR + tt * PS + 4 * q) = cr; *(LAS f32x4*)(XK + tt * PS + 4 * q) = ck; *(LAS f32x4*)(XV + tt * PS + 4 * q) = cv;
      u32x2 o; o.x = pk2(tanhf(cw[0]), tanhf(cw[1])); o.y = pk2(tanhf(cw[2]), tanhf(cw[3])); *(LAS u32x2*)(LW + tt * 144 + 8 * q) = o;
      o.x = pk2(ca[0], ca[1]); o.y = pk2(ca[2], ca[3]); *(LAS u32x2*)(LA + tt * 144 + 8 * q) = o;
      u32x4 o4; o4.x = pk2(sigm(cg0[0]), sigm(cg0[1])); o4.y = pk2(sigm(cg0[2]), sigm(cg0[3])); o4.z = pk2(sigm(cg1[0]), sigm(cg1[1])); o4.w = pk2(sigm(cg1[2]), sigm(cg1[3])); *(LAS u32x4*)(LG + tt * 272 + 16 * q) = o4; }
    __syncthreads();
    { f32x4 wl = (f32x4){0.f, 0.f, 0.f, 0.f}, al = wl, gl = wl;
#pragma unroll
      for (int ks = 0; ks < 2; ++ks) { const bf16x8 aw = *(const LAS bf16x8*)(LW + (ttile * 16 + fr) * 144 + 64 * ks + 16 * fq), aa = *(const LAS bf16x8*)(LA + (ttile * 16 + fr) * 144 + 64 * ks + 16 * fq);
          const bf16x8 bw = *(const bf16x8*)(WlT + (size_t)ncol * 64 + 32 * ks + 8 * fq), ba = *(const bf16x8*)(AlT + (size_t)ncol * 64 + 32 * ks + 8 * fq);
          wl = __builtin_amdgcn_mfma_f32_16x16x32_bf16(aw, bw, wl, 0, 0, 0); al = __builtin_amdgcn_mfma_f32_16x16x32_bf16(aa, ba, al, 0, 0, 0); }
#pragma unroll
      for (int ks = 0; ks < 4; ++ks) { const bf16x8 ag = *(const LAS bf16x8*)(LG + (ttile * 16 + fr) * 272 + 64 * ks + 16 * fq); const bf16x8 bg = *(const bf16x8*)(GlT + (size_t)ncol * 128 + 32 * ks + 8 * fq);
          gl = __builtin_amdgcn_mfma_f32_16x16x32_bf16(ag, bg, gl, 0, 0, 0); }
#pragma unroll
      for (int e = 0; e < 4; ++e) { const int tr = ttile * 16 + 4 * fq + e, nc = ntile * 16 + fr; PW[tr * PS + nc] = wl[e]; PA[tr * PS + nc] = al[e]; PG[tr * PS + nc] = gl[e]; } }
    __syncthreads();
    { const f32x4 c_w0 = *(const f32x4*)(w.w0 + c0), c_a0 = *(const f32x4*)(w.a0 + c0), c_kk = *(const f32x4*)(w.k_k + c0), c_ka = *(const f32x4*)(w.k_a + c0), c_rk = *(const f32x4*)(w.r_k + c0);
      const f32x4 wl = *(LAS f32x4*)(PW + tt * PS + 4 * q), al = *(LAS f32x4*)(PA + tt * PS + 4 * q), gl = *(LAS f32x4*)(PG + tt * PS + 4 * q);
      const f32x4 r4 = *(LAS f32x4*)(XR + tt * PS + 4 * q), k4 = *(LAS f32x4*)(XK + tt * PS + 4 * q), v4 = *(LAS f32x4*)(XV + tt * PS + 4 * q);
      f32x4 dec, a4, kkr, kp; float ssq = 0.f, cs = 0.f;
#pragma unroll
      for (int e = 0; e < 4; ++e) { dec[e] = decay_of(c_w0[e], wl[e]); a4[e] = sigm(c_a0[e] + al[e]); kkr[e] = k4[e] * c_kk[e]; ssq += kkr[e] * kkr[e]; kp[e] = k4[e] * (1.f + (a4[e] - 1.f) * c_ka[e]); cs += r4[e] * kp[e] * c_rk[e]; }
      ssq = red16(ssq); cs = red16(cs); const float inv = 1.f / fmaxf(sqrtf(ssq), 1e-12f);
      const f32x4 kk = kkr * inv;
      *(LAS f32x4*)(PW + tt * PS + 4 * q) = dec; *(LAS f32x4*)(PA + tt * PS + 4 * q) = -kk; *(LAS f32x4*)(PG + tt * PS + 4 * q) = kk * a4; *(LAS f32x4*)(XK + tt * PS + 4 * q) = kp;
      const size_t off = ((size_t)b * T_ + t0 + tt) * 512 + c0; *(f32x4*)(G + off) = gl; *(f32x4*)(BON + off) = v4 * cs; }
    __syncthreads();
    unsigned char* rec0 = REC + (size_t)(bh * 128 + c32 * 2) * RC_BYTES;
    if (tid < 128) { const int s = tid >> 6, k = tid & 63; float Dc = 1.f;
#pragma unroll
        for (int t = 0; t < 16; ++t) { const int o = (s * 16 + t) * PS + k; const float wv = PW[o], av = PA[o], bv = PG[o], kv = XK[o], rv = XR[o];
            PA[o] = av * Dc; Dc *= wv; const float inv = 1.f / Dc; PG[o] = bv * inv; XK[o] = kv * inv; XR[o] = rv * Dc; }
        *(float*)(rec0 + (size_t)s * RC_BYTES + RC_DC + 4 * k) = Dc; }
    __syncthreads();
    const int s = wid >> 2;
    unsigned char* rec = rec0 + (size_t)s * RC_BYTES;
    { const int which = wid & 3; const LAS float* X = (which < 2) ? PA : XR; const LAS float* Yv = (which & 1) ? XK : PG;
      f32x4 acc = (f32x4){0.f, 0.f, 0.f, 0.f};
#pragma unroll
      for (int m = 0; m < 4; ++m) { const f32x4 xa = *(const LAS f32x4*)(X + (s * 16 + fr) * PS + 16 * m + 4 * fq), yb = *(const LAS f32x4*)(Yv + (s * 16 + fr) * PS + 16 * m + 4 * fq);
#pragma unroll
          for (int j = 0; j < 4; ++j) acc = __builtin_amdgcn_mfma_f32_16x16x4f32(xa[j], yb[j], acc, 0, 0, 0); }
#pragma unroll
      for (int e = 0; e < 4; ++e) { const int t = 4 * fq + e; const bool keep = (which < 2) ? (fr < t) : (fr <= t); GM[((s * 4 + which) * 16 + t) * 20 + fr] = keep ? acc[e] : 0.f; } }
    __syncthreads();
    if (wid == 0 && lane < 32) { const int ss = lane >> 4, j = lane & 15; float x[16];
#pragma unroll
        for (int t = 0; t < 16; ++t) { float sum = (t == j) ? 1.f : 0.f; const LAS float* Lr = GM + ((ss * 4 + 0) * 16 + t) * 20;
#pragma unroll
            for (int i = 0; i < t; ++i) sum += Lr[i] * x[i];
            x[t] = sum; TM[(ss * 16 + t) * 20 + j] = sum; } }
    __syncthreads();
    { const f32x4 ta = *(const LAS f32x4*)(TM + (s * 16 + fr) * 20 + 4 * fq); f32x4 acc = (f32x4){0.f, 0.f, 0.f, 0.f};
#pragma unroll
      for (int j = 0; j < 4; ++j) acc = __builtin_amdgcn_mfma_f32_16x16x4f32(ta[j], PA[(s * 16 + 4 * fq + j) * PS + ntile * 16 + fr], acc, 0, 0, 0);
#pragma unroll
      for (int e = 0; e < 4; ++e) { const int t = 4 * fq + e, k = ntile * 16 + fr; PP[(s * 16 + t) * PS + k] = acc[e];
          *(bf16_t*)(rec + RC_P + t * 128 + ((((k >> 3) ^ ((t >> 1) & 7))) << 4) + (k & 7) * 2) = (bf16_t)f2bf(acc[e]); }
      if (ntile == 0) { f32x4 aq = (f32x4){0.f, 0.f, 0.f, 0.f};
#pragma unroll
          for (int j = 0; j < 4; ++j) aq = __builtin_amdgcn_mfma_f32_16x16x4f32(ta[j], GM[((s * 4 + 1) * 16 + 4 * fq + j) * 20 + fr], aq, 0, 0, 0);
#pragma unroll
          for (int e = 0; e < 4; ++e) { const int t = 4 * fq + e; QQ[(s * 16 + t) * 20 + fr] = aq[e];
              *(bf16_t*)(rec + RC_Q + t * 64 + ((((fr >> 3)) ^ ((t >> 2) & 3)) << 4) + (fr & 7) * 2) = (bf16_t)f2bf(aq[e]);
              *(bf16_t*)(rec + RC_Q + t * 64 + (((2 + (fr >> 3)) ^ ((t >> 2) & 3)) << 4) + (fr & 7) * 2) = (bf16_t)0; } } }
    __syncthreads();
    { const f32x4 ma = *(const LAS f32x4*)(GM + ((s * 4 + 2) * 16 + fr) * 20 + 4 * fq); f32x4 acc;
#pragma unroll
      for (int e = 0; e < 4; ++e) acc[e] = XR[(s * 16 + 4 * fq + e) * PS + ntile * 16 + fr];
#pragma unroll
      for (int j = 0; j < 4; ++j) acc = __builtin_amdgcn_mfma_f32_16x16x4f32(ma[j], PP[(s * 16 + 4 * fq + j) * PS + ntile * 16 + fr], acc, 0, 0, 0);
#pragma unroll
      for (int e = 0; e < 4; ++e) { const int t = 4 * fq + e, k = ntile * 16 + fr; *(bf16_t*)(rec + RC_P2 + t * 128 + ((((k >> 3) ^ ((t >> 1) & 7))) << 4) + (k & 7) * 2) = (bf16_t)f2bf(acc[e]); }
      if (ntile == 0) { f32x4 aq;
#pragma unroll
          for (int e = 0; e < 4; ++e) aq[e] = GM[((s * 4 + 3) * 16 + 4 * fq + e) * 20 + fr];
#pragma unroll
          for (int j = 0; j < 4; ++j) aq = __builtin_amdgcn_mfma_f32_16x16x4f32(ma[j], QQ[(s * 16 + 4 * fq + j) * 20 + fr], aq, 0, 0, 0);
#pragma unroll
          for (int e = 0; e < 4; ++e) { const int t = 4 * fq + e;
              *(bf16_t*)(rec + RC_Q2 + t * 64 + ((((fr >> 3)) ^ ((t >> 2) & 3)) << 4) + (fr & 7) * 2) = (bf16_t)f2bf(aq[e]);
              *(bf16_t*)(rec + RC_Q2 + t * 64 + (((2 + (fr >> 3)) ^ ((t >> 2) & 3)) << 4) + (fr & 7) * 2) = (bf16_t)0; } } }
    if (tid < 256) { const int ss = tid >> 7, k = (tid >> 1) & 63, half = tid & 1; const LAS float* src = half ? XK : PG; unsigned char* rr = rec0 + (size_t)ss * RC_BYTES + RC_BK + k * 64;
#pragma unroll
        for (int c = 0; c < 2; ++c) { u32x4 o; const LAS float* p = src + (ss * 16 + 8 * c) * PS + k;
            o.x = pk2(p[0], p[PS]); o.y = pk2(p[2 * PS], p[3 * PS]); o.z = pk2(p[4 * PS], p[5 * PS]); o.w = pk2(p[6 * PS], p[7 * PS]);
            *(u32x4*)(rr + (((half * 2 + c) ^ ((k >> 2) & 3)) << 4)) = o; } }
    else if (tid < 384) { const int ss = (tid - 256) >> 6, v = tid & 63; unsigned char* rr = rec0 + (size_t)ss * RC_BYTES + RC_VT + v * 32;
#pragma unroll
        for (int c = 0; c < 2; ++c) { u32x4 o; const LAS float* p = XV + (ss * 16 + 8 * c) * PS + v;
            o.x = pk2(p[0], p[PS]); o.y = pk2(p[2 * PS], p[3 * PS]); o.z = pk2(p[4 * PS], p[5 * PS]); o.w = pk2(p[6 * PS], p[7 * PS]);
            *(u32x4*)(rr + c * 16) = o; } }
    __syncthreads();
}

struct Ops { bf16x8 P0, P1, P20, P21, Q, Q2, VT, BK0, BK1, BK2, BK3; f32x4 DC0, DC1, DC2, DC3; };
__device__ __forceinline__ void load_ops(Ops& o, const unsigned char* rec, int fr, int fq, int v0) {
    const int sw8 = (fr >> 1) & 7, sw4 = (fr >> 2) & 3;
    o.P0 = *(const bf16x8*)(rec + RC_P + fr * 128 + ((fq ^ sw8) << 4)); o.P1 = *(const bf16x8*)(rec + RC_P + fr * 128 + (((4 + fq) ^ sw8) << 4));
    o.P20 = *(const bf16x8*)(rec + RC_P2 + fr * 128 + ((fq ^ sw8) << 4)); o.P21 = *(const bf16x8*)(rec + RC_P2 + fr * 128 + (((4 + fq) ^ sw8) << 4));
    o.Q = *(const bf16x8*)(rec + RC_Q + fr * 64 + ((fq ^ sw4) << 4)); o.Q2 = *(const bf16x8*)(rec + RC_Q2 + fr * 64 + ((fq ^ sw4) << 4));
    o.VT = *(const bf16x8*)(rec + RC_VT + (v0 + fr) * 32 + (fq & 1) * 16);
    o.BK0 = *(const bf16x8*)(rec + RC_BK + (fr) * 64 + ((fq ^ sw4) << 4)); o.BK1 = *(const bf16x8*)(rec + RC_BK + (16 + fr) * 64 + ((fq ^ sw4) << 4));
    o.BK2 = *(const bf16x8*)(rec + RC_BK + (32 + fr) * 64 + ((fq ^ sw4) << 4)); o.BK3 = *(const bf16x8*)(rec + RC_BK + (48 + fr) * 64 + ((fq ^ sw4) << 4));
    o.DC0 = *(const f32x4*)(rec + RC_DC + (4 * fq) * 4); o.DC1 = *(const f32x4*)(rec + RC_DC + (16 + 4 * fq) * 4); o.DC2 = *(const f32x4*)(rec + RC_DC + (32 + 4 * fq) * 4); o.DC3 = *(const f32x4*)(rec + RC_DC + (48 + 4 * fq) * 4);
}
__device__ __forceinline__ void hilo_store(LAS unsigned char* Shi, LAS unsigned char* Slo, int fr, int fq, int mt, f32x4 sv) {
    u32x2 hi, lo; hi.x = pk2(sv[0], sv[1]); hi.y = pk2(sv[2], sv[3]);
    const float r0 = sv[0] - __builtin_bit_cast(float, hi.x << 16), r1 = sv[1] - __builtin_bit_cast(float, hi.x & 0xffff0000u), r2 = sv[2] - __builtin_bit_cast(float, hi.y << 16), r3 = sv[3] - __builtin_bit_cast(float, hi.y & 0xffff0000u);
    lo.x = pk2(r0, r1); lo.y = pk2(r2, r3);
    *(LAS u32x2*)(Shi + fr * 144 + (16 * mt + 4 * fq) * 2) = hi; *(LAS u32x2*)(Slo + fr * 144 + (16 * mt + 4 * fq) * 2) = lo;
}
__device__ __forceinline__ void seq_step(const Ops& o, f32x4 (&st)[4], LAS unsigned char* Shi, LAS unsigned char* Slo, LAS unsigned char* Ul, int fr, int fq, float* yrow) {
    hilo_store(Shi, Slo, fr, fq, 0, st[0]); hilo_store(Shi, Slo, fr, fq, 1, st[1]); hilo_store(Shi, Slo, fr, fq, 2, st[2]); hilo_store(Shi, Slo, fr, fq, 3, st[3]);
    asm volatile("s_waitcnt lgkmcnt(0)" ::: "memory");
    const bf16x8 sh0 = *(const LAS bf16x8*)(Shi + fr * 144 + 16 * fq), sh1 = *(const LAS bf16x8*)(Shi + fr * 144 + 64 + 16 * fq), sl0 = *(const LAS bf16x8*)(Slo + fr * 144 + 16 * fq), sl1 = *(const LAS bf16x8*)(Slo + fr * 144 + 64 + 16 * fq);
    const bf16x8 zero8 = (bf16x8){0, 0, 0, 0, 0, 0, 0, 0}; const bf16x8 vq = (fq < 2) ? o.VT : zero8;
    f32x4 ut = (f32x4){0.f, 0.f, 0.f, 0.f}, yt = ut;
    ut = __builtin_amdgcn_mfma_f32_16x16x32_bf16(o.P0, sh0, ut, 0, 0, 0); yt = __builtin_amdgcn_mfma_f32_16x16x32_bf16(o.P20, sh0, yt, 0, 0, 0);
    ut = __builtin_amdgcn_mfma_f32_16x16x32_bf16(o.P1, sh1, ut, 0, 0, 0); yt = __builtin_amdgcn_mfma_f32_16x16x32_bf16(o.P21, sh1, yt, 0, 0, 0);
    ut = __builtin_amdgcn_mfma_f32_16x16x32_bf16(o.P0, sl0, ut, 0, 0, 0); yt = __builtin_amdgcn_mfma_f32_16x16x32_bf16(o.P20, sl0, yt, 0, 0, 0);
    ut = __builtin_amdgcn_mfma_f32_16x16x32_bf16(o.P1, sl1, ut, 0, 0, 0); yt = __builtin_amdgcn_mfma_f32_16x16x32_bf16(o.P21, sl1, yt, 0, 0, 0);
    ut = __builtin_amdgcn_mfma_f32_16x16x32_bf16(o.Q, vq, ut, 0, 0, 0); yt = __builtin_amdgcn_mfma_f32_16x16x32_bf16(o.Q2, vq, yt, 0, 0, 0);
    { u32x2 uu; uu.x = pk2(ut[0], ut[1]); uu.y = pk2(ut[2], ut[3]); *(LAS u32x2*)(Ul + fr * 48 + 8 * fq) = uu; }
#pragma unroll
    for (int e = 0; e < 4; ++e) yrow[(size_t)(4 * fq + e) * 512] = yt[e];
    asm volatile("s_waitcnt lgkmcnt(0)" ::: "memory");
    const bf16x8 uf = *(const LAS bf16x8*)(Ul + fr * 48 + 16 * (fq & 1)); const bf16x8 uv = (fq < 2) ? uf : o.VT;
    st[0] = __builtin_amdgcn_mfma_f32_16x16x32_bf16(o.BK0, uv, st[0], 0, 0, 0); st[1] = __builtin_amdgcn_mfma_f32_16x16x32_bf16(o.BK1, uv, st[1], 0, 0, 0);
    st[2] = __builtin_amdgcn_mfma_f32_16x16x32_bf16(o.BK2, uv, st[2], 0, 0, 0); st[3] = __builtin_amdgcn_mfma_f32_16x16x32_bf16(o.BK3, uv, st[3], 0, 0, 0);
    st[0] = st[0] * o.DC0; st[1] = st[1] * o.DC1; st[2] = st[2] * o.DC2; st[3] = st[3] * o.DC3;
}
__device__ __forceinline__ void seq_unit(LAS unsigned char* lds, int bh, int wv, const unsigned char* REC, float* Y, float* out) {
    const int lane = threadIdx.x & 63, fr = lane & 15, fq = lane >> 4, v0 = wv * 16, b = bh >> 3, h = bh & 7;
    LAS unsigned char* Shi = lds + wv * 5376; LAS unsigned char* Slo = Shi + 2304; LAS unsigned char* Ul = Slo + 2304;
    f32x4 st[4];
#pragma unroll
    for (int i = 0; i < 4; ++i) st[i] = (f32x4){0.f, 0.f, 0.f, 0.f};
    const unsigned char* rec = REC + (size_t)bh * 128 * RC_BYTES;
    float* ybase = Y + (size_t)b * T_ * 512 + h * 64 + v0 + fr;
    Ops A, B; load_ops(A, rec, fr, fq, v0);
    for (int c = 0; c < 128; c += 2) {
        load_ops(B, rec + (size_t)(c + 1) * RC_BYTES, fr, fq, v0);
        seq_step(A, st, Shi, Slo, Ul, fr, fq, ybase + (size_t)(c * 16) * 512);
        if (c + 2 < 128) load_ops(A, rec + (size_t)(c + 2) * RC_BYTES, fr, fq, v0);
        seq_step(B, st, Shi, Slo, Ul, fr, fq, ybase + (size_t)((c + 1) * 16) * 512);
    }
#pragma unroll
    for (int mt = 0; mt < 4; ++mt) *(f32x4*)(out + O_WKVP + ((size_t)(b * 8 + h) * 64 + v0 + fr) * 64 + 16 * mt + 4 * fq) = st[mt];
}

struct Args { const float* in[28]; float* out; unsigned char* ws; int ph_lo, ph_hi; };
constexpr int N_PH = 10;

__global__ void __launch_bounds__(512, 2) fwd_kernel(Args args) {
    extern __shared__ __attribute__((aligned(16))) unsigned char lds_raw[];
    LAS unsigned char* lds = (LAS unsigned char*)lds_raw;
    const int tid = threadIdx.x, lane = tid & 63, wid = __builtin_amdgcn_readfirstlane(tid >> 6);
    const int G = gridDim.x, bx = blockIdx.x;
    const int gw = bx * 8 + wid, NGW = G * 8;
    unsigned char* ws = args.ws; float* out = args.out;
    const float* x = args.in[0]; const float* xs = args.in[1];
    unsigned* ctl = (unsigned*)(ws + WS_CTL);
    float* SS1 = (float*)(ws + CTL_SS1); float* SS1S = (float*)(ws + CTL_SS1S); float* SS2 = (float*)(ws + CTL_SS2); float* SS2S = (float*)(ws + CTL_SS2S);
    bf16_t* WinT = (bf16_t*)(ws + WS_WIN); bf16_t* WaT = (bf16_t*)(ws + WS_WA); bf16_t* WbT = (bf16_t*)(ws + WS_WB); bf16_t* WoT = (bf16_t*)(ws + WS_WO); bf16_t* WupT = (bf16_t*)(ws + WS_WUP); bf16_t* WdnT = (bf16_t*)(ws + WS_WDN);
    bf16_t* WlT = (bf16_t*)(ws + WS_WL); bf16_t* AlT = (bf16_t*)(ws + WS_AL); bf16_t* GlT = (bf16_t*)(ws + WS_GL);
    unsigned char* sm = ws + WS_SMALL;
    bf16_t* H1S = (bf16_t*)(sm + SM_H1S); float* ZS = (float*)(sm + SM_ZS); bf16_t* ATTS = (bf16_t*)(sm + SM_ATTS); bf16_t* RWS = (bf16_t*)(sm + SM_RWS); bf16_t* MGS = (bf16_t*)(sm + SM_MGS); bf16_t* X1GS = (bf16_t*)(sm + SM_X1GS); bf16_t* US = (bf16_t*)(sm + SM_US);
    bf16_t* H1 = (bf16_t*)(ws + WS_H1); bf16_t* QKV = (bf16_t*)(ws + WS_QKV); bf16_t* ZB = (bf16_t*)(ws + WS_ZB); bf16_t* U = (bf16_t*)(ws + WS_U); bf16_t* GATE = (bf16_t*)(ws + WS_GATE);
    bf16_t* OG = (bf16_t*)(ws + WS_OG); float* LSE = (float*)(ws + WS_LSE); bf16_t* ATT = (bf16_t*)(ws + WS_ATT); bf16_t* RW = (bf16_t*)(ws + WS_RW); bf16_t* MG = (bf16_t*)(ws + WS_MG);
    float* Yb = (float*)(ws + WS_Y); float* Gb = (float*)(ws + WS_G); float* BON = (float*)(ws + WS_BON); float* TMP = (float*)(ws + WS_TMP);
    SP sp; sp.ZS = ZS; sp.b_gate = args.in[9]; sp.out = out; sp.xs = xs; sp.g2 = args.in[24]; sp.MGS = MGS; sp.X1GS = X1GS; sp.US = US; sp.SS1S = SS1S; sp.SS2S = SS2S;
    const int lo = args.ph_lo, hi = args.ph_hi;
    if (tid < 32) ((volatile LAS unsigned*)(lds + MISC_OFF))[tid] = 0u;
    __syncthreads();
    if (lo < 0) cg::this_grid().sync();
    XcdBarrier xbar = xcd_barrier_post((unsigned*)(ws + CTL_BAR), (volatile LAS unsigned*)(lds + MISC_OFF) + 8);
#ifndef MK_ONLY
#define MK_ONLY -1
#endif
#define IN(k) ((MK_ONLY < 0 || MK_ONLY == (k)) && lo <= (k) && (k) < hi)
#define SEAM(k) do { if (IN(k) && IN((k) + 1)) { xcd_barrier(xbar); } } while (0)

    if (IN(0)) {
        LAS float* scr = (LAS float*)(lds + wid * 16384);
        constexpr int I_IN = 16 * 192, I_A = 4 * 32, I_B = 8 * 32, I_O = 16 * 32, I_UP = 16 * 128, I_DN = 64 * 32, I_WL = 16, I_AL = 16, I_GL = 32;
        constexpr int NITEMS = I_IN + I_A + I_B + I_O + I_UP + I_DN + I_WL + I_AL + I_GL;
        for (int it = gw; it < NITEMS; it += NGW) {
            int r = it;
            if (r < I_IN) { p0_transpose_item(args.in[8], 1024, 6144, WinT, scr, r, lane); continue; } r -= I_IN;
            if (r < I_A) { p0_transpose_item(args.in[21], 256, 1024, WaT, scr, r, lane); continue; } r -= I_A;
            if (r < I_B) { p0_transpose_item(args.in[22], 512, 1024, WbT, scr, r, lane); continue; } r -= I_B;
            if (r < I_O) { p0_transpose_item(args.in[23], 1024, 1024, WoT, scr, r, lane); continue; } r -= I_O;
            if (r < I_UP) { p0_transpose_item(args.in[25], 1024, 4096, WupT, scr, r, lane); continue; } r -= I_UP;
            if (r < I_DN) { p0_transpose_item(args.in[26], 4096, 1024, WdnT, scr, r, lane); continue; } r -= I_DN;
            if (r < I_WL) { p0_transpose_item(args.in[12], 64, 512, WlT, scr, r, lane); continue; } r -= I_WL;
            if (r < I_AL) { p0_transpose_item(args.in[14], 64, 512, AlT, scr, r, lane); continue; } r -= I_AL;
            p0_transpose_item(args.in[15], 128, 512, GlT, scr, r, lane);
        }
        for (int m = gw; m < M_ + MS_; m += NGW) { if (m < M_) rms_row_to_bf16(x + (size_t)m * D_, args.in[7], H1 + (size_t)m * D_, lane); else rms_row_to_bf16(xs + (size_t)(m - M_) * D_, args.in[7], H1S + (size_t)(m - M_) * D_, lane); }
        __syncthreads();
    }
    SEAM(0);
    if (IN(1)) {
        pg8::Gemm g{H1, WinT, M_, NIN_, D_}; pg8::StaticOrder S; S.init(M_, NIN_, G, bx);
        EpiZ E{QKV, ZB, GATE, args.in[9], out};
        pg8::gemm_phase<EpiZ, pg8::StaticOrder, true, true>(lds, g, S, E);
        sample_gemm<0>(lds, H1S, D_, WinT, nullptr, 0, nullptr, NIN_, sp);
    }
    SEAM(1);
    RwW w; w.mu = args.in[10]; w.w0 = args.in[11]; w.wl = args.in[12]; w.a0 = args.in[13]; w.al = args.in[14]; w.gl = args.in[15]; w.k_k = args.in[16]; w.k_a = args.in[17]; w.r_k = args.in[18]; w.gn_g = args.in[19]; w.gn_b = args.in[20];
    unsigned char* REC = ws + WS_REC;
    if (IN(2)) {
        for (int it = bx; it < 4096; it += G) prep_item(lds, it, ZB, w, WlT, AlT, GlT, Gb, BON, REC);
    }
    SEAM(2);
    if (IN(3)) {
        if (bx < 64 && wid < 4) seq_unit(lds, bx, wid, REC, Yb, out);
        __syncthreads();
        volatile LAS int* qslot = (volatile LAS int*)(lds + MISC_OFF);
        constexpr int NQ = 32 + 256 + 1536;
        for (;;) {
            if (tid == 0) *qslot = (int)atomicAdd(ctl, 1u);
            __syncthreads(); const int item = *qslot; __syncthreads();
            if (item >= NQ) break;
            if (item < 32) sample_attn(lds, item, ZS, args.in[2], args.in[3], args.in[4], ATTS);
            else if (item < 288) sample_rwkv(lds, item - 32, ZS, args.in[5], args.in[6], w, out, RWS);
            else attn_unit(lds, item - 288, QKV, OG, LSE);
        }
    }
    SEAM(3);
    if (IN(4)) {
        const float* gn_g = args.in[19]; const float* gn_b = args.in[20];
        for (int m = gw; m < M_; m += NGW) {
            { const int hs = lane >> 4; const float l0 = LSE[(size_t)m * 12 + hs], l1 = LSE[(size_t)m * 12 + 4 + hs], l2 = LSE[(size_t)m * 12 + 8 + hs]; const float mm = fmaxf(l0, fmaxf(l1, l2));
              const float w0 = __expf(l0 - mm), w1 = __expf(l1 - mm), w2 = __expf(l2 - mm); const float inv = 1.f / (w0 + w1 + w2);
              const f32x4 o0 = load4bf(OG + (size_t)m * 768 + 4 * lane), o1 = load4bf(OG + (size_t)m * 768 + 256 + 4 * lane), o2 = load4bf(OG + (size_t)m * 768 + 512 + 4 * lane);
              store4bf(ATT + (size_t)m * 256 + 4 * lane, (o0 * w0 + o1 * w1 + o2 * w2) * inv); }
            { const size_t off = (size_t)m * 512 + 8 * lane; const f32x4 y0 = *(const f32x4*)(Yb + off), y1 = *(const f32x4*)(Yb + off + 4);
              const float mu = red8((y0[0] + y0[1]) + (y0[2] + y0[3]) + (y1[0] + y1[1]) + (y1[2] + y1[3])) * (1.f / 64.f); const f32x4 d0 = y0 - mu, d1 = y1 - mu;
              const float var = red8((d0[0] * d0[0] + d0[1] * d0[1]) + (d0[2] * d0[2] + d0[3] * d0[3]) + (d1[0] * d1[0] + d1[1] * d1[1]) + (d1[2] * d1[2] + d1[3] * d1[3])) * (1.f / 64.f); const float rstd = rsqrtf(var + GN_EPS);
              const f32x4 g0 = *(const f32x4*)(gn_g + 8 * lane), g1 = *(const f32x4*)(gn_g + 8 * lane + 4), b0 = *(const f32x4*)(gn_b + 8 * lane), b1 = *(const f32x4*)(gn_b + 8 * lane + 4);
              const f32x4 bo0 = *(const f32x4*)(BON + off), bo1 = *(const f32x4*)(BON + off + 4), gg0 = *(const f32x4*)(Gb + off), gg1 = *(const f32x4*)(Gb + off + 4);
              store8bf(RW + off, (d0 * rstd * g0 + b0 + bo0) * gg0, (d1 * rstd * g1 + b1 + bo1) * gg1); }
        }
    }
    SEAM(4);
    if (IN(5)) {
        pg8::StaticOrder S; S.init(M_, D_, G, bx);
        int ka = 256, kb = 512; asm volatile("" : "+s"(ka), "+s"(kb));
        { pg8::Gemm g{ATT, WaT, M_, D_, ka}; EpiPA E{GATE, TMP}; pg8::gemm_phase<EpiPA, pg8::StaticOrder, true, true>(lds, g, S, E); }
        { pg8::Gemm g{RW, WbT, M_, D_, kb}; EpiPB E{GATE, TMP, MG}; pg8::gemm_phase<EpiPB, pg8::StaticOrder, true, true>(lds, g, S, E); }
        sample_gemm<1>(lds, ATTS, 256, WaT, RWS, 512, WbT, D_, sp);
    }
    SEAM(5);
    if (IN(6)) {
        pg8::Gemm g{MG, WoT, M_, D_, D_}; pg8::StaticOrder S; S.init(M_, D_, G, bx);
        EpiRes<true> E{x, out + O_Y, H1, args.in[24], SS1};
        pg8::gemm_phase<EpiRes<true>, pg8::StaticOrder, true, true>(lds, g, S, E);
        sample_gemm<2>(lds, MGS, D_, WoT, nullptr, 0, nullptr, D_, sp);
    }
    SEAM(6);
    if (IN(7)) {
        pg8::Gemm g{H1, WupT, M_, FF_, D_}; pg8::StaticOrder S; S.init(M_, FF_, G, bx);
        EpiUp E{SS1, U};
        pg8::gemm_phase<EpiUp, pg8::StaticOrder, true, true>(lds, g, S, E);
        sample_gemm<3>(lds, X1GS, D_, WupT, nullptr, 0, nullptr, FF_, sp);
    }
    SEAM(7);
    if (IN(8)) {
        pg8::Gemm g{U, WdnT, M_, D_, FF_}; pg8::StaticOrder S; S.init(M_, D_, G, bx);
        EpiRes<false> E{out + O_Y, out + O_Y, nullptr, nullptr, SS2};
        pg8::gemm_phase<EpiRes<false>, pg8::StaticOrder, true, true>(lds, g, S, E);
        sample_gemm<4>(lds, US, FF_, WdnT, nullptr, 0, nullptr, D_, sp);
    }
    SEAM(8);
    if (IN(9)) {
        const float* gf = args.in[27];
        for (int m = gw; m < M_ + MS_; m += NGW) {
            float* row = (m < M_) ? (out + O_Y + (size_t)m * D_) : (out + O_YS + (size_t)(m - M_) * D_); const float ss = (m < M_) ? SS2[m] : SS2S[m - M_];
            const float rs = rsqrtf(ss * (1.f / D_) + NORM_EPS);
#pragma unroll
            for (int j = 0; j < 4; ++j) { f32x4* p = (f32x4*)row + lane + 64 * j; const f32x4 gg = *((const f32x4*)gf + lane + 64 * j); *p = *p * rs * gg; }
        }
    }
#undef IN
#undef SEAM
}
}

#ifndef MK_N_LAUNCHES
#define MK_N_LAUNCHES 1
#endif
extern "C" void kernel_launch(void* const* d_in, const int* in_sizes, int n_in, void* d_out, int out_size, void* d_ws, size_t ws_size, hipStream_t stream) {
    static int grid = 0;
    if (grid == 0) {
        if (n_in != 28 || (size_t)out_size != mk::O_END || ws_size < mk::WS_END) { fprintf(stderr, "kernel_launch: unexpected shapes: n_in %d out %d ws %zu\n", n_in, out_size, ws_size); grid = -1; return; }
        int dev = 0, cus = 0, per_cu = 0;
        if (hipGetDevice(&dev) != hipSuccess || hipDeviceGetAttribute(&cus, hipDeviceAttributeMultiprocessorCount, dev) != hipSuccess) { grid = -1; return; }
        if (hipFuncSetAttribute((const void*)mk::fwd_kernel, hipFuncAttributeMaxDynamicSharedMemorySize, mk::LDS_BYTES) != hipSuccess) { fprintf(stderr, "kernel_launch: hipFuncSetAttribute failed\n"); grid = -1; return; }
        if (hipOccupancyMaxActiveBlocksPerMultiprocessor(&per_cu, (const void*)mk::fwd_kernel, 512, mk::LDS_BYTES) != hipSuccess || per_cu < 1) { fprintf(stderr, "kernel_launch: occupancy query says %d\n", per_cu); }
        (void)hipGetLastError();
        grid = cus;
    }
    if (grid < 0) return;
    (void)hipMemsetAsync((char*)d_ws + mk::WS_CTL, 0, mk::CTL_ZERO_BYTES, stream);
    mk::Args a{};
    for (int i = 0; i < 28; ++i) a.in[i] = (const float*)d_in[i];
    a.out = (float*)d_out; a.ws = (unsigned char*)d_ws;
    if (MK_N_LAUNCHES == 1) {
        a.ph_lo = 0; a.ph_hi = mk::N_PH;
        void* params[] = {&a};
        hipError_t e = hipLaunchCooperativeKernel((const void*)mk::fwd_kernel, dim3(grid), dim3(512), params, mk::LDS_BYTES, stream);
        if (e != hipSuccess) fprintf(stderr, "cooperative launch failed: %s (grid %d)\n", hipGetErrorString(e), grid);
    } else {
        for (int ph = 0; ph < mk::N_PH; ++ph) { a.ph_lo = ph; a.ph_hi = ph + 1; hipLaunchKernelGGL(mk::fwd_kernel, dim3(grid), dim3(512), mk::LDS_BYTES, stream, a); }
    }
}
```

Measured before the change: 1.119 ms.

## Prefetch next prep item loads, parallelize decay scan, use fast math intrinsics

The RWKV prep phase now loads the next item's token-shift inputs from global memory into registers while the current item computes, hiding load latency. The cumulative-decay scan is spread across all waves, one array per wave, instead of running on only two waves. The bf16 packing stores for keys, values and gates move earlier so they overlap the triangular solve. Sigmoid, tanh and log1p switch to fast reciprocal and exp approximations, and wave IDs are made scalar via readfirstlane. Probe repeat macros are added but default to 1, with a slight precision risk from the approximations.

```diff
diff --git a/kernel.hip b/kernel.hip
--- a/kernel.hip
+++ b/kernel.hip
@@ -152,6 +152,15 @@
 }
 }
 
+#ifndef PROBE_PREP
+#define PROBE_PREP 1
+#endif
+#ifndef PROBE_SEQ
+#define PROBE_SEQ 1
+#endif
+#ifndef PROBE_ATTN
+#define PROBE_ATTN 1
+#endif
 #ifndef MK_USE_CG
 #define MK_USE_CG 1
 #endif
@@ -182,7 +191,8 @@
 __device__ __forceinline__ float bf2f(unsigned short h) { return __builtin_bit_cast(float, (unsigned)h << 16); }
 __device__ __forceinline__ unsigned f2bf(float f) { unsigned u = __builtin_bit_cast(unsigned, f); return (u + 0x7fffu + ((u >> 16) & 1u)) >> 16; }
 __device__ __forceinline__ unsigned pk2(float lo, float hi) { return f2bf(lo) | (f2bf(hi) << 16); }
-__device__ __forceinline__ float sigm(float x) { return 1.f / (1.f + __expf(-x)); }
+__device__ __forceinline__ float sigm(float x) { return __builtin_amdgcn_rcpf(1.f + __expf(-x)); }
+__device__ __forceinline__ float tanh_fast(float x) { return 1.f - 2.f * __builtin_amdgcn_rcpf(1.f + __expf(2.f * x)); }
 __device__ __forceinline__ void store8bf(bf16_t* p, f32x4 v0, f32x4 v1) { u32x4 w; w.x = cvt_pk_bf16(v0[0], v0[1]); w.y = cvt_pk_bf16(v0[2], v0[3]); w.z = cvt_pk_bf16(v1[0], v1[1]); w.w = cvt_pk_bf16(v1[2], v1[3]); *(u32x4*)p = w; }
 __device__ __forceinline__ void store4bf(bf16_t* p, f32x4 v) { u32x2 w; w.x = cvt_pk_bf16(v[0], v[1]); w.y = cvt_pk_bf16(v[2], v[3]); *(u32x2*)p = w; }
 __device__ __forceinline__ f32x4 load4bf(const bf16_t* p) { const u32x2 w = *(const u32x2*)p; f32x4 r; r[0] = __builtin_bit_cast(float, w.x << 16); r[1] = __builtin_bit_cast(float, w.x & 0xffff0000u); r[2] = __builtin_bit_cast(float, w.y << 16); r[3] = __builtin_bit_cast(float, w.y & 0xffff0000u); return r; }
@@ -440,7 +450,8 @@
 
 constexpr int AT_KS = 0, AT_VT = 36864, AT_PS = 72704;
 __device__ __forceinline__ void attn_unit(LAS unsigned char* lds, int item, const bf16_t* QKV, bf16_t* OG, float* LSE) {
-    const int tid = threadIdx.x, wid = tid >> 6, lane = tid & 63, fr = lane & 15, fq = lane >> 4;
+    int tid_ = threadIdx.x; asm volatile("" : "+v"(tid_));
+    const int tid = tid_, wid = __builtin_amdgcn_readfirstlane(tid >> 6), lane = tid & 63, fr = lane & 15, fq = lane >> 4;
     const int blk = item & 15, hs = (item >> 4) & 3, g = (item >> 6) % 3, b = item / 192;
     const int dsh = 2 * g, dil = 1 << dsh, nbk = 16 >> dsh, r = blk / nbk, n = blk % nbk, h = g * 4 + hs;
     const float slope = exp2f(-8.0f * (float)(h + 1) / 12.0f);
@@ -541,7 +552,7 @@
 }
 
 struct RwW { const float *mu, *w0, *a0, *k_k, *k_a, *r_k, *gn_g, *gn_b, *wl, *al, *gl; };
-__device__ __forceinline__ float decay_of(float w0c, float wl) { const float x = -(w0c + wl); const float sp = fmaxf(x, 0.f) + log1pf(__expf(-fabsf(x))); return __expf(-__expf(-sp - 0.5f)); }
+__device__ __forceinline__ float decay_of(float w0c, float wl) { const float x = -(w0c + wl); const float sp = fmaxf(x, 0.f) + __logf(1.f + __expf(-fabsf(x))); return __expf(-__expf(-sp - 0.5f)); }
 
 __device__ __forceinline__ void sample_rwkv(LAS unsigned char* lds, int item, const float* ZS, const float* state_wkv, const float* state_shift, const RwW w, float* out, bf16_t* RWS) {
     const int tid = threadIdx.x, wid = tid >> 6, lane = tid & 63; const int b = item >> 3, h = item & 7;
@@ -584,8 +595,18 @@
 constexpr int RC_P = 0, RC_P2 = 2048, RC_Q = 4096, RC_Q2 = 5120, RC_BK = 6144, RC_VT = 10240, RC_DC = 12288, RC_BYTES = 12544;
 constexpr int PS = 68;
 constexpr int PR_XR = 0, PR_XK = 8704, PR_XV = 17408, PR_PW = 26112, PR_PA = 34816, PR_PG = 43520, PR_LW = 52224, PR_LA = 56832, PR_LG = 61440, PR_GM = 70144, PR_TM = 80384, PR_PP = 82944, PR_QQ = 91648;
-__device__ __forceinline__ void prep_item(LAS unsigned char* lds, int item, const bf16_t* ZB, const RwW w, const bf16_t* WlT, const bf16_t* AlT, const bf16_t* GlT, float* G, float* BON, unsigned char* REC) {
-    const int tid = threadIdx.x, wid = tid >> 6, lane = tid & 63, fr = lane & 15, fq = lane >> 4;
+struct PrepLd { u32x2 c[7], p[7]; };
+__device__ __forceinline__ f32x4 ub4(u32x2 w) { f32x4 r; r[0] = __builtin_bit_cast(float, w.x << 16); r[1] = __builtin_bit_cast(float, w.x & 0xffff0000u); r[2] = __builtin_bit_cast(float, w.y << 16); r[3] = __builtin_bit_cast(float, w.y & 0xffff0000u); return r; }
+__device__ __forceinline__ void prep_load(PrepLd& ld, int item, const bf16_t* ZB) {
+    const int tid = threadIdx.x, tt = tid >> 4, q = tid & 15; const int bh = item >> 6, c32 = item & 63, b = bh >> 3, h = bh & 7, t = c32 * 32 + tt, c0 = h * 64 + 4 * q;
+    const bf16_t* cur = ZB + ((size_t)b * T_ + t) * ZBW; const bf16_t* prv = cur - ZBW; const bool hp = t > 0; const u32x2 z = (u32x2){0u, 0u};
+    ld.c[0] = *(const u32x2*)(cur + c0); ld.c[1] = *(const u32x2*)(cur + 512 + c0); ld.c[2] = *(const u32x2*)(cur + 1024 + c0); ld.c[3] = *(const u32x2*)(cur + 1536 + 4 * q); ld.c[4] = *(const u32x2*)(cur + 1600 + 4 * q); ld.c[5] = *(const u32x2*)(cur + 1664 + 8 * q); ld.c[6] = *(const u32x2*)(cur + 1668 + 8 * q);
+    ld.p[0] = hp ? *(const u32x2*)(prv + c0) : z; ld.p[1] = hp ? *(const u32x2*)(prv + 512 + c0) : z; ld.p[2] = hp ? *(const u32x2*)(prv + 1024 + c0) : z; ld.p[3] = hp ? *(const u32x2*)(prv + 1536 + 4 * q) : z; ld.p[4] = hp ? *(const u32x2*)(prv + 1600 + 4 * q) : z;
+    ld.p[5] = hp ? *(const u32x2*)(prv + 1664 + 8 * q) : z; ld.p[6] = hp ? *(const u32x2*)(prv + 1668 + 8 * q) : z;
+}
+__device__ __forceinline__ void prep_item(LAS unsigned char* lds, int item, int next_item, PrepLd& ld, const bf16_t* ZB, const RwW w, const bf16_t* WlT, const bf16_t* AlT, const bf16_t* GlT, float* G, float* BON, unsigned char* REC) {
+    int tid_ = threadIdx.x; asm volatile("" : "+v"(tid_));
+    const int tid = tid_, wid = __builtin_amdgcn_readfirstlane(tid >> 6), lane = tid & 63, fr = lane & 15, fq = lane >> 4;
     const int bh = item >> 6, c32 = item & 63, b = bh >> 3, h = bh & 7, t0 = c32 * 32;
     LAS float* XR = (LAS float*)(lds + PR_XR); LAS float* XK = (LAS float*)(lds + PR_XK); LAS float* XV = (LAS float*)(lds + PR_XV);
     LAS float* PW = (LAS float*)(lds + PR_PW); LAS float* PA = (LAS float*)(lds + PR_PA); LAS float* PG = (LAS float*)(lds + PR_PG);
@@ -593,19 +614,17 @@
     LAS float* GM = (LAS float*)(lds + PR_GM); LAS float* TM = (LAS float*)(lds + PR_TM); LAS float* PP = (LAS float*)(lds + PR_PP); LAS float* QQ = (LAS float*)(lds + PR_QQ);
     const int ttile = wid >> 2, ntile = wid & 3; const int ncol = h * 64 + ntile * 16 + fr;
     const int tt = tid >> 4, q = tid & 15, c0 = h * 64 + 4 * q;
-    { const int t = t0 + tt; const bf16_t* cur = ZB + ((size_t)b * T_ + t) * ZBW; const bf16_t* prv = cur - ZBW; const bool hp = t > 0;
-      const f32x4 z4 = (f32x4){0.f, 0.f, 0.f, 0.f};
-      f32x4 cr = load4bf(cur + c0), ck = load4bf(cur + 512 + c0), cv = load4bf(cur + 1024 + c0), cw = load4bf(cur + 1536 + 4 * q), ca = load4bf(cur + 1600 + 4 * q), cg0 = load4bf(cur + 1664 + 8 * q), cg1 = load4bf(cur + 1668 + 8 * q);
-      f32x4 pr = hp ? load4bf(prv + c0) : z4, pk = hp ? load4bf(prv + 512 + c0) : z4, pv = hp ? load4bf(prv + 1024 + c0) : z4, pw = hp ? load4bf(prv + 1536 + 4 * q) : z4, pa = hp ? load4bf(prv + 1600 + 4 * q) : z4,
-            pg0 = hp ? load4bf(prv + 1664 + 8 * q) : z4, pg1 = hp ? load4bf(prv + 1668 + 8 * q) : z4;
-      const f32x4 mu_r = *(const f32x4*)(w.mu + c0), mu_k = *(const f32x4*)(w.mu + 512 + c0), mu_v = *(const f32x4*)(w.mu + 1024 + c0);
+    { const f32x4 mu_r = *(const f32x4*)(w.mu + c0), mu_k = *(const f32x4*)(w.mu + 512 + c0), mu_v = *(const f32x4*)(w.mu + 1024 + c0);
       const f32x4 mu_w = *(const f32x4*)(w.mu + 1536 + 4 * q), mu_a = *(const f32x4*)(w.mu + 1600 + 4 * q), mu_g0 = *(const f32x4*)(w.mu + 1664 + 8 * q), mu_g1 = *(const f32x4*)(w.mu + 1668 + 8 * q);
+      f32x4 cr = ub4(ld.c[0]), ck = ub4(ld.c[1]), cv = ub4(ld.c[2]), cw = ub4(ld.c[3]), ca = ub4(ld.c[4]), cg0 = ub4(ld.c[5]), cg1 = ub4(ld.c[6]);
+      const f32x4 pr = ub4(ld.p[0]), pk = ub4(ld.p[1]), pv = ub4(ld.p[2]), pw = ub4(ld.p[3]), pa = ub4(ld.p[4]), pg0 = ub4(ld.p[5]), pg1 = ub4(ld.p[6]);
       cr = cr + (pr - cr) * mu_r; ck = ck + (pk - ck) * mu_k; cv = cv + (pv - cv) * mu_v; cw = cw + (pw - cw) * mu_w; ca = ca + (pa - ca) * mu_a; cg0 = cg0 + (pg0 - cg0) * mu_g0; cg1 = cg1 + (pg1 - cg1) * mu_g1;
       *(LAS f32x4*)(XR + tt * PS + 4 * q) = cr; *(LAS f32x4*)(XK + tt * PS + 4 * q) = ck; *(LAS f32x4*)(XV + tt * PS + 4 * q) = cv;
-      u32x2 o; o.x = pk2(tanhf(cw[0]), tanhf(cw[1])); o.y = pk2(tanhf(cw[2]), tanhf(cw[3])); *(LAS u32x2*)(LW + tt * 144 + 8 * q) = o;
+      u32x2 o; o.x = pk2(tanh_fast(cw[0]), tanh_fast(cw[1])); o.y = pk2(tanh_fast(cw[2]), tanh_fast(cw[3])); *(LAS u32x2*)(LW + tt * 144 + 8 * q) = o;
       o.x = pk2(ca[0], ca[1]); o.y = pk2(ca[2], ca[3]); *(LAS u32x2*)(LA + tt * 144 + 8 * q) = o;
       u32x4 o4; o4.x = pk2(sigm(cg0[0]), sigm(cg0[1])); o4.y = pk2(sigm(cg0[2]), sigm(cg0[3])); o4.z = pk2(sigm(cg1[0]), sigm(cg1[1])); o4.w = pk2(sigm(cg1[2]), sigm(cg1[3])); *(LAS u32x4*)(LG + tt * 272 + 16 * q) = o4; }
     __syncthreads();
+    if (next_item >= 0) prep_load(ld, next_item, ZB);
     { f32x4 wl = (f32x4){0.f, 0.f, 0.f, 0.f}, al = wl, gl = wl;
 #pragma unroll
       for (int ks = 0; ks < 2; ++ks) { const bf16x8 aw = *(const LAS bf16x8*)(LW + (ttile * 16 + fr) * 144 + 64 * ks + 16 * fq), aa = *(const LAS bf16x8*)(LA + (ttile * 16 + fr) * 144 + 64 * ks + 16 * fq);
@@ -629,11 +648,15 @@
       const size_t off = ((size_t)b * T_ + t0 + tt) * 512 + c0; *(f32x4*)(G + off) = gl; *(f32x4*)(BON + off) = v4 * cs; }
     __syncthreads();
     unsigned char* rec0 = REC + (size_t)(bh * 128 + c32 * 2) * RC_BYTES;
-    if (tid < 128) { const int s = tid >> 6, k = tid & 63; float Dc = 1.f;
-#pragma unroll
-        for (int t = 0; t < 16; ++t) { const int o = (s * 16 + t) * PS + k; const float wv = PW[o], av = PA[o], bv = PG[o], kv = XK[o], rv = XR[o];
-            PA[o] = av * Dc; Dc *= wv; const float inv = 1.f / Dc; PG[o] = bv * inv; XK[o] = kv * inv; XR[o] = rv * Dc; }
-        *(float*)(rec0 + (size_t)s * RC_BYTES + RC_DC + 4 * k) = Dc; }
+    { const int s1 = wid >> 2, arr = wid & 3, k = lane; float Dc = 1.f; LAS float* dst = arr == 0 ? PA : (arr == 1 ? PG : (arr == 2 ? XK : XR));
+      float wv[16], xv[16];
+#pragma unroll
+      for (int t = 0; t < 16; ++t) { const int o = (s1 * 16 + t) * PS + k; wv[t] = PW[o]; xv[t] = dst[o]; }
+#pragma unroll
+      for (int t = 0; t < 16; ++t) { const int o = (s1 * 16 + t) * PS + k; const float Dp = Dc; Dc *= wv[t];
+          float f; if (arr == 0) f = Dp; else if (arr == 3) f = Dc; else f = __builtin_amdgcn_rcpf(Dc);
+          dst[o] = xv[t] * f; }
+      if (arr == 0) *(float*)(rec0 + (size_t)s1 * RC_BYTES + RC_DC + 4 * k) = Dc; }
     __syncthreads();
     const int s = wid >> 2;
     unsigned char* rec = rec0 + (size_t)s * RC_BYTES;
@@ -646,12 +669,23 @@
 #pragma unroll
       for (int e = 0; e < 4; ++e) { const int t = 4 * fq + e; const bool keep = (which < 2) ? (fr < t) : (fr <= t); GM[((s * 4 + which) * 16 + t) * 20 + fr] = keep ? acc[e] : 0.f; } }
     __syncthreads();
+    if (tid >= 256) { const int u = tid - 256; const int ss = u >> 7, k = (u >> 1) & 63, half = u & 1; const LAS float* src = half ? XK : PG; unsigned char* rr = rec0 + (size_t)ss * RC_BYTES + RC_BK + k * 64;
+#pragma unroll
+        for (int c = 0; c < 2; ++c) { u32x4 o; const LAS float* p = src + (ss * 16 + 8 * c) * PS + k;
+            o.x = pk2(p[0], p[PS]); o.y = pk2(p[2 * PS], p[3 * PS]); o.z = pk2(p[4 * PS], p[5 * PS]); o.w = pk2(p[6 * PS], p[7 * PS]);
+            *(u32x4*)(rr + (((half * 2 + c) ^ ((k >> 2) & 3)) << 4)) = o; } }
+    else if (tid >= 128) { const int ss = (tid - 128) >> 6, v = tid & 63; unsigned char* rr = rec0 + (size_t)ss * RC_BYTES + RC_VT + v * 32;
+#pragma unroll
+        for (int c = 0; c < 2; ++c) { u32x4 o; const LAS float* p = XV + (ss * 16 + 8 * c) * PS + v;
+            o.x = pk2(p[0], p[PS]); o.y = pk2(p[2 * PS], p[3 * PS]); o.z = pk2(p[4 * PS], p[5 * PS]); o.w = pk2(p[6 * PS], p[7 * PS]);
+            *(u32x4*)(rr + c * 16) = o; } }
     if (wid == 0 && lane < 32) { const int ss = lane >> 4, j = lane & 15; float x[16];
 #pragma unroll
         for (int t = 0; t < 16; ++t) { float sum = (t == j) ? 1.f : 0.f; const LAS float* Lr = GM + ((ss * 4 + 0) * 16 + t) * 20;
 #pragma unroll
             for (int i = 0; i < t; ++i) sum += Lr[i] * x[i];
-            x[t] = sum; TM[(ss * 16 + t) * 20 + j] = sum; } }
+            x[t] = sum; TM[(ss * 16 + t) * 20 + j] = sum;
+            if ((t & 3) == 3) asm volatile("" ::: "memory"); } }
     __syncthreads();
     { const f32x4 ta = *(const LAS f32x4*)(TM + (s * 16 + fr) * 20 + 4 * fq); f32x4 acc = (f32x4){0.f, 0.f, 0.f, 0.f};
 #pragma unroll
@@ -683,16 +717,6 @@
           for (int e = 0; e < 4; ++e) { const int t = 4 * fq + e;
               *(bf16_t*)(rec + RC_Q2 + t * 64 + ((((fr >> 3)) ^ ((t >> 2) & 3)) << 4) + (fr & 7) * 2) = (bf16_t)f2bf(aq[e]);
               *(bf16_t*)(rec + RC_Q2 + t * 64 + (((2 + (fr >> 3)) ^ ((t >> 2) & 3)) << 4) + (fr & 7) * 2) = (bf16_t)0; } } }
-    if (tid < 256) { const int ss = tid >> 7, k = (tid >> 1) & 63, half = tid & 1; const LAS float* src = half ? XK : PG; unsigned char* rr = rec0 + (size_t)ss * RC_BYTES + RC_BK + k * 64;
-#pragma unroll
-        for (int c = 0; c < 2; ++c) { u32x4 o; const LAS float* p = src + (ss * 16 + 8 * c) * PS + k;
-            o.x = pk2(p[0], p[PS]); o.y = pk2(p[2 * PS], p[3 * PS]); o.z = pk2(p[4 * PS], p[5 * PS]); o.w = pk2(p[6 * PS], p[7 * PS]);
-            *(u32x4*)(rr + (((half * 2 + c) ^ ((k >> 2) & 3)) << 4)) = o; } }
-    else if (tid < 384) { const int ss = (tid - 256) >> 6, v = tid & 63; unsigned char* rr = rec0 + (size_t)ss * RC_BYTES + RC_VT + v * 32;
-#pragma unroll
-        for (int c = 0; c < 2; ++c) { u32x4 o; const LAS float* p = XV + (ss * 16 + 8 * c) * PS + v;
-            o.x = pk2(p[0], p[PS]); o.y = pk2(p[2 * PS], p[3 * PS]); o.z = pk2(p[4 * PS], p[5 * PS]); o.w = pk2(p[6 * PS], p[7 * PS]);
-            *(u32x4*)(rr + c * 16) = o; } }
     __syncthreads();
 }
 
@@ -814,18 +838,22 @@
     RwW w; w.mu = args.in[10]; w.w0 = args.in[11]; w.wl = args.in[12]; w.a0 = args.in[13]; w.al = args.in[14]; w.gl = args.in[15]; w.k_k = args.in[16]; w.k_a = args.in[17]; w.r_k = args.in[18]; w.gn_g = args.in[19]; w.gn_b = args.in[20];
     unsigned char* REC = ws + WS_REC;
     if (IN(2)) {
-        for (int it = bx; it < 4096; it += G) prep_item(lds, it, ZB, w, WlT, AlT, GlT, Gb, BON, REC);
+        for (int rep = 0; rep < PROBE_PREP; ++rep)
+        { PrepLd ld; prep_load(ld, bx, ZB);
+          for (int it = bx; it < 4096; it += G) prep_item(lds, it, (it + G < 4096) ? it + G : -1, ld, ZB, w, WlT, AlT, GlT, Gb, BON, REC); }
     }
     SEAM(2);
     if (IN(3)) {
+        for (int rep = 0; rep < PROBE_SEQ; ++rep)
         if (bx < 64 && wid < 4) seq_unit(lds, bx, wid, REC, Yb, out);
         __syncthreads();
         volatile LAS int* qslot = (volatile LAS int*)(lds + MISC_OFF);
         constexpr int NQ = 32 + 256 + 1536;
         for (;;) {
             if (tid == 0) *qslot = (int)atomicAdd(ctl, 1u);
-            __syncthreads(); const int item = *qslot; __syncthreads();
-            if (item >= NQ) break;
+            __syncthreads(); int item = *qslot; __syncthreads();
+            if (item >= NQ * PROBE_ATTN) break;
+            item = item % NQ;
             if (item < 32) sample_attn(lds, item, ZS, args.in[2], args.in[3], args.in[4], ATTS);
             else if (item < 288) sample_rwkv(lds, item - 32, ZS, args.in[5], args.in[6], w, out, RWS);
             else attn_unit(lds, item - 288, QKV, OG, LSE);
```

Result: faster. 1.063 ms (-5.0%).
